# Performance work log

Measured on AMD Instinct MI355X. Metric: run time of the kernel, lower is better.

## Reference

```python
"""One inference step of a hybrid diffusion / flow-matching backbone (DEPTH trunk layers).

Each layer: adaLN modulation (shift/scale/gate from SiLU(cond) through a per-layer linear map),
RMSNorm pre-norm, ONE combined input projection whose columns are partitioned into
  * head group A: windowed grouped-query attention (8 query heads, 2 kv heads, head_dim 64,
    window 128 on either side, learned per-head sink logit, 2-D axial rotary on latent tokens)
  * head group B: bidirectional RG-LRU (Griffin), 8 channel blocks of 64, centred width-4
    depthwise conv, one associative scan per direction with separate gate/decay parameters,
    multiplied by a GeLU gate branch,
concatenated into ONE output projection; gated residual; RMSNorm + modulation; PEER
product-key expert retrieval channel mixer; gated residual. Final RMSNorm.
Context tokens form an un-noised prefix using the same weights, modulated by c_ctx, reading only
context tokens; latent tokens read their window of latent keys plus all context keys in one
softmax, and their RG-LRU scans start from the final context scan state of each direction.

Inputs:
  x_prompt  (BATCH, SEQ, D_MODEL)          context tokens of new requests
  x_sample  (DEC_BATCH, DEC_SEQ, D_MODEL)  noisy latent tokens (grid rows = DEC_SEQ // GRID_W)
  cache_k   (DEC_BATCH, DEPTH, PAST_LEN, N_KV_HEADS, HEAD_DIM)  cached context keys (no rotary)
  cache_v   (DEC_BATCH, DEPTH, PAST_LEN, N_KV_HEADS, HEAD_DIM)  cached context values
  state_rnn (DEC_BATCH, DEPTH, 2, D_RNN)   final context RG-LRU states [forward, backward]
  c         (DEC_BATCH, D_MODEL)           conditioning vector of latent requests
  c_ctx     (D_MODEL,)                     learned context modulation vector
  + weights
Outputs (tuple):
  y_prompt  (BATCH, SEQ, D_MODEL)
  y_sample  (DEC_BATCH, DEC_SEQ, D_MODEL)
  new_k     (BATCH, DEPTH, SEQ, N_KV_HEADS, HEAD_DIM)
  new_v     (BATCH, DEPTH, SEQ, N_KV_HEADS, HEAD_DIM)
  new_rnn   (BATCH, DEPTH, 2, D_RNN)
"""
import functools
import jax, jax.numpy as jnp
from jax import lax

D_MODEL = 1024
BATCH = 32
SEQ = 256
DEPTH = 1
DEC_BATCH = 8
DEC_SEQ = 1024
PAST_LEN = 256

GRID_W = 64
N_HEADS = 8
N_KV_HEADS = 2
HEAD_DIM = 64
GROUP = N_HEADS // N_KV_HEADS
ATTN_W = N_HEADS * HEAD_DIM
KV_W = N_KV_HEADS * HEAD_DIM
WINDOW = 128
ATTN_SCALE = HEAD_DIM ** -0.5
ROPE_BASE = 10000.0
ROPE_PAIRS_AXIS = HEAD_DIM // 4
D_RNN = 512
N_RNN_BLOCKS = 8
RNN_BLOCK = D_RNN // N_RNN_BLOCKS
CONV_W = 4
CONV_LEFT = 2
RG_C = 8.0
D_MIX = ATTN_W + D_RNN
D_IN = ATTN_W + 2 * KV_W + 2 * D_RNN
N_MOD = 6
PEER_HEADS = 8
N_KEYS = 128
N_EXPERTS = N_KEYS * N_KEYS
PEER_DQ = 256
PEER_TOPK = 16
PEER_BLOCK = 128
EPS = 1e-6


def rms_norm(x, g):
    xf = x.astype(jnp.float32)
    y = xf * lax.rsqrt(jnp.mean(xf * xf, axis=-1, keepdims=True) + EPS)
    return (y * g.astype(jnp.float32)).astype(x.dtype)


def modulated_norm(x, g, shift, scale):
    return rms_norm(x, g) * (1 + scale) + shift


def adaln_mods(cvec, w_mod, b_mod):
    m = jnp.einsum('...d,de->...e', jax.nn.silu(cvec), w_mod) + b_mod
    return jnp.split(m, N_MOD, axis=-1)


def centred_dwconv(x, conv_w, conv_b):
    S = x.shape[1]
    xp = jnp.pad(x, ((0, 0), (CONV_LEFT, CONV_W - 1 - CONV_LEFT), (0, 0)))
    y = conv_b
    for j in range(CONV_W):
        y = y + xp[:, j:j + S] * conv_w[j]
    return y


def mixer_inputs(h, w_in, conv_w, conv_b):
    B, S = h.shape[:2]
    p = jnp.einsum('bsd,dp->bsp', h, w_in)
    q, k, v, xr, yg = jnp.split(p, [ATTN_W, ATTN_W + KV_W, ATTN_W + 2 * KV_W, ATTN_W + 2 * KV_W + D_RNN], axis=-1)
    q = q.reshape(B, S, N_HEADS, HEAD_DIM)
    k = k.reshape(B, S, N_KV_HEADS, HEAD_DIM)
    v = v.reshape(B, S, N_KV_HEADS, HEAD_DIM)
    xr = centred_dwconv(xr, conv_w, conv_b)
    return q, k, v, xr, yg


def block_diag(x, w):
    xb = x.reshape(x.shape[:-1] + (N_RNN_BLOCKS, RNN_BLOCK))
    return jnp.einsum('bsnc,ncd->bsnd', xb, w).reshape(x.shape)


def _lin_combine(left, right):
    a1, b1 = left
    a2, b2 = right
    return (a1 * a2, a2 * b1 + b2)


def rglru_direction(xr, w_a, b_a, w_i, b_i, lam, h0, reverse):
    xf = xr.astype(jnp.float32)
    r = jax.nn.sigmoid(block_diag(xf, w_a) + b_a)
    gi = jax.nn.sigmoid(block_diag(xf, w_i) + b_i)
    log_a = -RG_C * r * jax.nn.softplus(-lam.astype(jnp.float32))
    a = jnp.exp(log_a)
    b = jnp.sqrt(-jnp.expm1(2.0 * log_a)) * gi * xf
    a_cum, b_cum = lax.associative_scan(_lin_combine, (a, b), reverse=reverse, axis=1)
    return a_cum * h0[:, None, :].astype(jnp.float32) + b_cum


def rglru_mixer(xr, yg, rg_w_a, rg_b_a, rg_w_i, rg_b_i, rg_lambda, h0_f, h0_b):
    hf = rglru_direction(xr, rg_w_a[0], rg_b_a[0], rg_w_i[0], rg_b_i[0], rg_lambda[0], h0_f, False)
    hb = rglru_direction(xr, rg_w_a[1], rg_b_a[1], rg_w_i[1], rg_b_i[1], rg_lambda[1], h0_b, True)
    o = ((hf + hb) * jax.nn.gelu(yg.astype(jnp.float32))).astype(xr.dtype)
    return o, hf[:, -1], hb[:, 0]


def axial_rope(rows):
    row = jnp.repeat(jnp.arange(rows, dtype=jnp.float32), GRID_W)
    col = jnp.tile(jnp.arange(GRID_W, dtype=jnp.float32), rows)
    inv = ROPE_BASE ** (-jnp.arange(ROPE_PAIRS_AXIS, dtype=jnp.float32) / ROPE_PAIRS_AXIS)
    ang = jnp.concatenate([row[:, None] * inv, col[:, None] * inv], axis=-1)
    return jnp.cos(ang), jnp.sin(ang)


def apply_rope(x, cos, sin):
    xf = x.astype(jnp.float32)
    c = cos[None, :, None, :]
    s = sin[None, :, None, :]
    x1, x2 = xf[..., :HEAD_DIM // 2], xf[..., HEAD_DIM // 2:]
    return jnp.concatenate([x1 * c - x2 * s, x2 * c + x1 * s], axis=-1).astype(x.dtype)


def context_attention(q, k, v, sink):
    B, S = q.shape[:2]
    qg = q.reshape(B, S, N_KV_HEADS, GROUP, HEAD_DIM)
    s = jnp.einsum('bqkgd,bckd->bkgqc', qg, k).astype(jnp.float32) * ATTN_SCALE
    sk = jnp.broadcast_to(sink.astype(jnp.float32).reshape(1, N_KV_HEADS, GROUP, 1, 1), s.shape[:-1] + (1,))
    p = jax.nn.softmax(jnp.concatenate([s, sk], axis=-1), axis=-1)[..., :-1]
    o = jnp.einsum('bkgqc,bckd->bqkgd', p.astype(v.dtype), v)
    return o.reshape(B, S, ATTN_W)


def band_blocks(t, nb):
    B = t.shape[0]
    tp = jnp.pad(t, ((0, 0), (WINDOW, WINDOW), (0, 0), (0, 0))).reshape(B, nb + 2, WINDOW, N_KV_HEADS, HEAD_DIM)
    return jnp.concatenate([tp[:, :-2], tp[:, 1:-1], tp[:, 2:]], axis=2)


def latent_attention(q, k, v, sink, *, cos, sin, k_ctx, v_ctx):
    B, S = q.shape[:2]
    nb = S // WINDOW
    q = apply_rope(q, cos, sin)
    k = apply_rope(k, cos, sin)
    qb = q.reshape(B, nb, WINDOW, N_KV_HEADS, GROUP, HEAD_DIM)
    k_band = band_blocks(k, nb)
    v_band = band_blocks(v, nb)
    s_band = jnp.einsum('bnqkgd,bnckd->bkgnqc', qb, k_band).astype(jnp.float32) * ATTN_SCALE
    s_ctx = jnp.einsum('bnqkgd,bckd->bkgnqc', qb, k_ctx).astype(jnp.float32) * ATTN_SCALE
    blk = jnp.arange(nb)[:, None, None]
    qpos = blk * WINDOW + jnp.arange(WINDOW)[None, :, None]
    kpos = (blk - 1) * WINDOW + jnp.arange(3 * WINDOW)[None, None, :]
    mask = (jnp.abs(qpos - kpos) <= WINDOW) & (kpos >= 0) & (kpos < S)
    s_band = jnp.where(mask, s_band, -jnp.inf)
    sk = jnp.broadcast_to(sink.astype(jnp.float32).reshape(1, N_KV_HEADS, GROUP, 1, 1, 1), s_ctx.shape[:-1] + (1,))
    p = jax.nn.softmax(jnp.concatenate([s_band, s_ctx, sk], axis=-1), axis=-1)
    n_band = 3 * WINDOW
    n_ctx = k_ctx.shape[1]
    p_band = p[..., :n_band].astype(v.dtype)
    p_ctx = p[..., n_band:n_band + n_ctx].astype(v.dtype)
    o = (jnp.einsum('bkgnqc,bnckd->bnqkgd', p_band, v_band)
         + jnp.einsum('bkgnqc,bckd->bnqkgd', p_ctx, v_ctx))
    return o.reshape(B, S, ATTN_W)


def peer(h, w_query, sub_keys, u_tab, v_tab):
    B, S, D = h.shape
    xt = h.reshape((B * S) // PEER_BLOCK, PEER_BLOCK, D)

    def retrieve(xb):
        q = jnp.einsum('td,dhq->thq', xb, w_query)
        q1, q2 = jnp.split(q, 2, axis=-1)
        s1 = jnp.einsum('thq,hkq->thk', q1, sub_keys[:, 0]).astype(jnp.float32)
        s2 = jnp.einsum('thq,hkq->thk', q2, sub_keys[:, 1]).astype(jnp.float32)
        v1, i1 = lax.top_k(s1, PEER_TOPK)
        v2, i2 = lax.top_k(s2, PEER_TOPK)
        cand = (v1[..., :, None] + v2[..., None, :]).reshape(PEER_BLOCK, PEER_HEADS, PEER_TOPK * PEER_TOPK)
        cid = (i1[..., :, None] * N_KEYS + i2[..., None, :]).reshape(PEER_BLOCK, PEER_HEADS, PEER_TOPK * PEER_TOPK)
        best, pos = lax.top_k(cand, PEER_TOPK)
        eid = jnp.take_along_axis(cid, pos, axis=-1)
        g = jax.nn.softmax(best, axis=-1)
        u = jnp.take(u_tab, eid, axis=0)
        act = jax.nn.gelu(jnp.einsum('td,thkd->thk', xb, u).astype(jnp.float32))
        vv = jnp.take(v_tab, eid, axis=0)
        return jnp.einsum('thk,thkd->td', (g * act).astype(vv.dtype), vv)

    return lax.map(retrieve, xt).reshape(B, S, D)


def trunk_layer(x, mods, lw, attend, h0_f, h0_b):
    (g_mix, g_ffn, w_in, conv_w, conv_b, rg_w_a, rg_b_a, rg_w_i, rg_b_i, rg_lambda,
     attn_sink, w_out, pq, psk, pu, pv) = lw
    sh1, sc1, ga1, sh2, sc2, ga2 = mods
    h = modulated_norm(x, g_mix, sh1, sc1)
    q, k, v, xr, yg = mixer_inputs(h, w_in, conv_w, conv_b)
    o_att = attend(q, k, v, attn_sink)
    o_rnn, hf, hb = rglru_mixer(xr, yg, rg_w_a, rg_b_a, rg_w_i, rg_b_i, rg_lambda, h0_f, h0_b)
    mix = jnp.concatenate([o_att, o_rnn.astype(o_att.dtype)], axis=-1)
    x = x + ga1 * jnp.einsum('bsm,md->bsd', mix, w_out)
    h2 = modulated_norm(x, g_ffn, sh2, sc2)
    x = x + ga2 * peer(h2, pq, psk, pu, pv)
    return x, k, v, hf, hb


def setup_inputs(seed: int = 0) -> dict:
    key = jax.random.key(seed)
    ks = jax.random.split(key, 32)
    f32 = jnp.float32
    nrm = lambda k, shape, s: jax.random.normal(k, shape, f32) * s
    a0 = jax.random.uniform(ks[13], (DEPTH, 2, D_RNN), f32, 0.9, 0.999)
    sig = a0 ** (1.0 / RG_C)
    rg_lambda = jnp.log(sig) - jnp.log1p(-sig)
    return {
        "x_prompt": nrm(ks[0], (BATCH, SEQ, D_MODEL), 1.0),
        "x_sample": nrm(ks[1], (DEC_BATCH, DEC_SEQ, D_MODEL), 1.0),
        "cache_k": nrm(ks[2], (DEC_BATCH, DEPTH, PAST_LEN, N_KV_HEADS, HEAD_DIM), 1.0),
        "cache_v": nrm(ks[3], (DEC_BATCH, DEPTH, PAST_LEN, N_KV_HEADS, HEAD_DIM), 1.0),
        "state_rnn": nrm(ks[4], (DEC_BATCH, DEPTH, 2, D_RNN), 0.5),
        "c": nrm(ks[5], (DEC_BATCH, D_MODEL), 1.0),
        "c_ctx": nrm(ks[6], (D_MODEL,), 1.0),
        "w_mod": nrm(ks[7], (DEPTH, D_MODEL, N_MOD * D_MODEL), 0.5 * D_MODEL ** -0.5),
        "b_mod": nrm(ks[8], (DEPTH, N_MOD * D_MODEL), 0.02),
        "g_norm_mix": 1.0 + nrm(ks[9], (DEPTH, D_MODEL), 0.1),
        "g_norm_ffn": 1.0 + nrm(ks[10], (DEPTH, D_MODEL), 0.1),
        "w_in": nrm(ks[11], (DEPTH, D_MODEL, D_IN), D_MODEL ** -0.5),
        "conv_w": nrm(ks[12], (DEPTH, CONV_W, D_RNN), CONV_W ** -0.5),
        "conv_b": nrm(ks[14], (DEPTH, D_RNN), 0.02),
        "rg_w_a": nrm(ks[15], (DEPTH, 2, N_RNN_BLOCKS, RNN_BLOCK, RNN_BLOCK), RNN_BLOCK ** -0.5),
        "rg_b_a": nrm(ks[16], (DEPTH, 2, D_RNN), 0.02),
        "rg_w_i": nrm(ks[17], (DEPTH, 2, N_RNN_BLOCKS, RNN_BLOCK, RNN_BLOCK), RNN_BLOCK ** -0.5),
        "rg_b_i": nrm(ks[18], (DEPTH, 2, D_RNN), 0.02),
        "rg_lambda": rg_lambda,
        "attn_sink": nrm(ks[19], (DEPTH, N_HEADS), 0.5),
        "w_out": nrm(ks[20], (DEPTH, D_MIX, D_MODEL), D_MIX ** -0.5),
        "peer_w_query": nrm(ks[21], (DEPTH, D_MODEL, PEER_HEADS, PEER_DQ), D_MODEL ** -0.5),
        "peer_sub_keys": nrm(ks[22], (DEPTH, PEER_HEADS, 2, N_KEYS, PEER_DQ // 2), (PEER_DQ // 2) ** -0.5),
        "peer_u": nrm(ks[23], (DEPTH, N_EXPERTS, D_MODEL), D_MODEL ** -0.5),
        "peer_v": nrm(ks[24], (DEPTH, N_EXPERTS, D_MODEL), PEER_HEADS ** -0.5),
        "g_final": 1.0 + nrm(ks[25], (D_MODEL,), 0.1),
    }


def reference(x_prompt, x_sample, cache_k, cache_v, state_rnn, c, c_ctx, w_mod, b_mod,
              g_norm_mix, g_norm_ffn, w_in, conv_w, conv_b, rg_w_a, rg_b_a, rg_w_i, rg_b_i,
              rg_lambda, attn_sink, w_out, peer_w_query, peer_sub_keys, peer_u, peer_v, g_final):
    n_lat = x_sample.shape[1]
    rows = n_lat // GRID_W
    cos, sin = axial_rope(rows)
    xp, xs = x_prompt, x_sample
    h_zero = jnp.zeros((x_prompt.shape[0], D_RNN), jnp.float32)
    ks_out, vs_out, hs_out = [], [], []
    for l in range(DEPTH):
        lw = (g_norm_mix[l], g_norm_ffn[l], w_in[l], conv_w[l], conv_b[l], rg_w_a[l], rg_b_a[l],
              rg_w_i[l], rg_b_i[l], rg_lambda[l], attn_sink[l], w_out[l], peer_w_query[l],
              peer_sub_keys[l], peer_u[l], peer_v[l])
        mods_ctx = adaln_mods(c_ctx, w_mod[l], b_mod[l])
        mods_lat = [m[:, None, :] for m in adaln_mods(c, w_mod[l], b_mod[l])]
        xp, k_l, v_l, hf_l, hb_l = trunk_layer(xp, mods_ctx, lw, context_attention, h_zero, h_zero)
        ks_out.append(k_l)
        vs_out.append(v_l)
        hs_out.append(jnp.stack([hf_l, hb_l], axis=1))
        lat_attend = functools.partial(latent_attention, cos=cos, sin=sin,
                                       k_ctx=cache_k[:, l], v_ctx=cache_v[:, l])
        xs, _, _, _, _ = trunk_layer(xs, mods_lat, lw, lat_attend, state_rnn[:, l, 0], state_rnn[:, l, 1])
    y_prompt = rms_norm(xp, g_final)
    y_sample = rms_norm(xs, g_final)
    new_k = jnp.stack(ks_out, axis=1)
    new_v = jnp.stack(vs_out, axis=1)
    new_rnn = jnp.stack(hs_out, axis=1)
    return (y_prompt, y_sample, new_k, new_v, new_rnn)
```

## Files before the change

### kernel.hip

```cpp
#include <hip/hip_runtime.h>
#include <cstdio>
#include <cstdint>

#ifndef MK_DUP
#define MK_DUP -1
#endif
#ifndef MK_DRY_SKIP
#define MK_DRY_SKIP 0
#endif
#ifndef MK_N_LAUNCHES
#define MK_N_LAUNCHES 1
#endif

namespace pg8 {
#define PG8_LAS __attribute__((address_space(3)))
typedef unsigned short bf16_t;
typedef short bf16x8 __attribute__((ext_vector_type(8)));
typedef float f32x4 __attribute__((ext_vector_type(4)));
typedef unsigned u32x4 __attribute__((ext_vector_type(4)));
typedef unsigned u32x2 __attribute__((ext_vector_type(2)));
constexpr int BM = 256, BK = 64, HALF = 128, HTB = HALF * BK * 2, STAGE_BYTES = 8 * HTB, NXCD = 8, WGM = 8;

__host__ __device__ __forceinline__ int lds_byte(int r, int c) { const int st = (r >> 4) * 2 + (c >> 5), rr = r & 15, cc = c & 31, ob = rr * 64 + cc * 2; return st * 1024 + (ob ^ (((ob >> 9) & 1) << 5)); }
__host__ __device__ __forceinline__ void stage_rc(int b, int& R, int& C) { const int st = b / 1024, sb = b % 1024, swz = sb ^ (((sb >> 9) & 1) << 5); R = (st >> 1) * 16 + swz / 64; C = (st & 1) * 32 + (swz % 64) / 2; }
__host__ __device__ __forceinline__ int perm32(int rho) { const int n = rho >> 4, i = rho & 15; return 8 * (i >> 2) + 4 * n + (i & 3); }

struct Unit { int pm, pn; };
struct Gemm { const bf16_t* A; const bf16_t* Bt; int M, N, K; };

struct StaticOrder {
    int nM, nN, nwg, G, c;
    __host__ __device__ void init(int M, int N, int G_, int c_) { nM = M / BM; nN = N / BM; nwg = nM * nN; G = G_; c = c_; }
    __host__ __device__ bool next(int i, Unit& u) const {
        const long L = (long)i * G + c; if (L >= nwg) return false;
        int wgid = (int)L; { const int q = nwg / NXCD, r = nwg % NXCD, xcd = wgid % NXCD, off = wgid / NXCD; wgid = (xcd < r ? xcd * (q + 1) : r * (q + 1) + (xcd - r) * q) + off; }
        const int nig = WGM * nN, gid = wgid / nig, fm = gid * WGM, gsz = (nM - fm) < WGM ? (nM - fm) : WGM;
        u.pm = fm + ((wgid % nig) % gsz); u.pn = (wgid % nig) / gsz; return true;
    }
    __device__ __forceinline__ void a_ready(const Unit&) const {}
    __device__ __forceinline__ void done(const Unit&) const {}
};

__device__ __forceinline__ unsigned cvt_pk_bf16(float lo, float hi) { unsigned r; asm volatile("v_cvt_pk_bf16_f32 %0, %1, %2" : "=v"(r) : "v"(lo), "v"(hi)); return r; }

template <class Epi, class Sched, bool ALIGN_EPI = false, bool SP2 = false>
__device__ __forceinline__ void gemm_phase(PG8_LAS unsigned char* lds, const Gemm g, const Sched& S, const Epi& E) {
    const int tid = threadIdx.x, wid = __builtin_amdgcn_readfirstlane(tid >> 6), lane = tid & 63, wr = wid >> 2, wc = wid & 3, fr = lane & 15, fq = lane >> 4;
    const int K = g.K, nt = K / BK;
    unsigned voffA[2], voffB[2];
#pragma unroll
    for (int i = 0; i < 2; ++i) { int R, C; stage_rc(tid * 16 + i * 8192, R, C); const int Rb = Epi::PERM ? ((R & ~31) + perm32(R & 31)) : R;
        voffA[i] = (unsigned)(R * K + C) * 2u; voffB[i] = (unsigned)(Rb * K + C) * 2u; }
    const size_t kstep = (size_t)(BK * 2);
    const size_t hstep = (size_t)HALF * K * 2;
    const size_t tstep = 2 * hstep;
    const unsigned ldsw = (unsigned)wid * 1024u;
    const int aoff = lds_byte(wr * 64 + fr, fq * 8), boff = lds_byte(wc * 32 + fr, fq * 8);
#define PG8_SA(b, h) (((b) * 2 + (h)) * HTB)
#define PG8_SB(b, h) ((4 + (b) * 2 + (h)) * HTB)
#define PG8_STAGE(bufoff, gbase, voff) do { _Pragma("unroll") for (int _i = 0; _i < 2; ++_i) \
        __builtin_amdgcn_global_load_lds((const unsigned*)((const char*)(gbase) + (voff)[_i]), (PG8_LAS unsigned*)(lds + (bufoff) + ldsw + _i * 8192), 16, 0, 0); } while (0)
#define PG8_LDA(dst, b, h) do { _Pragma("unroll") for (int m = 0; m < 4; ++m) _Pragma("unroll") for (int k = 0; k < 2; ++k) dst[m][k] = *(const PG8_LAS bf16x8*)(lds + PG8_SA(b, h) + aoff + m * 2048 + k * 1024); } while (0)
#define PG8_LDB(dst, b, h) do { _Pragma("unroll") for (int n = 0; n < 2; ++n) _Pragma("unroll") for (int k = 0; k < 2; ++k) dst[n][k] = *(const PG8_LAS bf16x8*)(lds + PG8_SB(b, h) + boff + n * 2048 + k * 1024); } while (0)
#define PG8_MMA(ai, bj, At, Bt) do { __builtin_amdgcn_s_setprio(1); _Pragma("unroll") for (int m = 0; m < 4; ++m) _Pragma("unroll") for (int n = 0; n < 2; ++n) _Pragma("unroll") for (int k = 0; k < 2; ++k) \
        acc[ai][bj][m][n] = __builtin_amdgcn_mfma_f32_16x16x32_bf16(Bt[n][k], At[m][k], acc[ai][bj][m][n], 0, 0, 0); __builtin_amdgcn_s_setprio(0); } while (0)
#define PG8_WAIT_V(n) asm volatile("s_waitcnt vmcnt(" #n ")" ::: "memory")
#define PG8_WAIT_L(n) asm volatile("s_waitcnt lgkmcnt(" #n ")" ::: "memory")
#define PG8_BAR __builtin_amdgcn_s_barrier()
#define PG8_SCHED __builtin_amdgcn_sched_barrier(0)
    Unit cur, nxt; int ui = 0;
    if (!S.next(0, cur)) return;
    f32x4 acc[2][2][4][2];
#pragma unroll
    for (int a = 0; a < 2; ++a)
#pragma unroll
        for (int b = 0; b < 2; ++b)
#pragma unroll
            for (int m = 0; m < 4; ++m)
#pragma unroll
                for (int n = 0; n < 2; ++n) acc[a][b][m][n] = (f32x4){0.f, 0.f, 0.f, 0.f};
    bf16x8 At[4][2], B0[2][2], B1[2][2];
    const char* cA = (const char*)g.A + (size_t)cur.pm * tstep; const char* cB = (const char*)g.Bt + (size_t)cur.pn * tstep;
    S.a_ready(cur);
    if constexpr (SP2) {
        PG8_STAGE(PG8_SB(0, 0), cB, voffB); PG8_STAGE(PG8_SB(0, 1), cB + hstep, voffB); PG8_STAGE(PG8_SA(0, 0), cA, voffA); PG8_STAGE(PG8_SA(0, 1), cA + hstep, voffA);
        if (wr == 1) PG8_BAR;
        PG8_WAIT_V(2); PG8_BAR;
        PG8_STAGE(PG8_SB(1, 0), cB + kstep, voffB); PG8_STAGE(PG8_SA(1, 0), cA + kstep, voffA); PG8_STAGE(PG8_SB(1, 1), cB + hstep + kstep, voffB);
        PG8_WAIT_V(6); PG8_BAR;
    } else {
        PG8_STAGE(PG8_SB(0, 0), cB, voffB); PG8_STAGE(PG8_SA(0, 0), cA, voffA); PG8_STAGE(PG8_SB(0, 1), cB + hstep, voffB); PG8_STAGE(PG8_SA(0, 1), cA + hstep, voffA);
        if (wr == 1) PG8_BAR;
        PG8_WAIT_V(4); PG8_BAR;
        PG8_STAGE(PG8_SB(1, 0), cB + kstep, voffB); PG8_STAGE(PG8_SA(1, 0), cA + kstep, voffA); PG8_STAGE(PG8_SB(1, 1), cB + hstep + kstep, voffB);
        PG8_WAIT_V(6); PG8_BAR;
    }
    for (;;) {
        const bool has_next = S.next(ui + 1, nxt);
        const char* nA = has_next ? (const char*)g.A + (size_t)nxt.pm * tstep : cA; const char* nB = has_next ? (const char*)g.Bt + (size_t)nxt.pn * tstep : cB;
        for (int t = 0; t < nt; t += 2) {
            const bool last = (t == nt - 2);
            const char* a1 = cA + (size_t)(t + 1) * kstep;
            const char* a2 = last ? nA : cA + (size_t)(t + 2) * kstep; const char* b2 = last ? nB : cB + (size_t)(t + 2) * kstep;
            const char* a3 = a2 + kstep; const char* b3 = b2 + kstep;
            if (last && has_next) S.a_ready(nxt);
            if constexpr (SP2) {
            PG8_LDB(B0, 0, 0); PG8_LDB(B1, 0, 1); PG8_SCHED; PG8_LDA(At, 0, 0); PG8_STAGE(PG8_SA(1, 1), a1 + hstep, voffA);
            PG8_WAIT_V(8); PG8_WAIT_L(0); PG8_BAR; PG8_MMA(0, 0, At, B0); PG8_MMA(0, 1, At, B1); PG8_BAR; PG8_SCHED;
            PG8_LDA(At, 0, 1); PG8_STAGE(PG8_SB(0, 0), b2, voffB); PG8_STAGE(PG8_SB(0, 1), b2 + hstep, voffB); PG8_STAGE(PG8_SA(0, 0), a2, voffA);
            PG8_WAIT_V(8); PG8_WAIT_L(0); PG8_BAR; PG8_MMA(1, 0, At, B0); PG8_MMA(1, 1, At, B1); PG8_BAR; PG8_SCHED;
            PG8_LDB(B0, 1, 0); PG8_LDB(B1, 1, 1); PG8_SCHED; PG8_LDA(At, 1, 0); PG8_STAGE(PG8_SA(0, 1), a2 + hstep, voffA);
            PG8_WAIT_V(8); PG8_WAIT_L(0); PG8_BAR; PG8_MMA(0, 0, At, B0); PG8_MMA(0, 1, At, B1); PG8_BAR; PG8_SCHED;
            PG8_LDA(At, 1, 1); PG8_STAGE(PG8_SB(1, 0), b3, voffB); PG8_STAGE(PG8_SB(1, 1), b3 + hstep, voffB); PG8_STAGE(PG8_SA(1, 0), a3, voffA);
            PG8_WAIT_V(8); PG8_WAIT_L(0); PG8_BAR; PG8_MMA(1, 0, At, B0); PG8_MMA(1, 1, At, B1); PG8_BAR; PG8_SCHED;
            } else {
            PG8_LDB(B0, 0, 0); PG8_SCHED; PG8_LDA(At, 0, 0); PG8_STAGE(PG8_SA(1, 1), a1 + hstep, voffA);
            PG8_WAIT_L(8); PG8_BAR; PG8_WAIT_L(0); PG8_MMA(0, 0, At, B0); PG8_BAR; PG8_SCHED;
            PG8_LDB(B1, 0, 1); PG8_STAGE(PG8_SB(0, 0), b2, voffB);
            PG8_BAR; PG8_WAIT_L(0); PG8_MMA(0, 1, At, B1); PG8_BAR;
            PG8_LDA(At, 0, 1); PG8_STAGE(PG8_SA(0, 0), a2, voffA);
            PG8_BAR; PG8_WAIT_L(0); PG8_MMA(1, 0, At, B0); PG8_BAR; PG8_SCHED;
            PG8_STAGE(PG8_SB(0, 1), b2 + hstep, voffB);
            PG8_WAIT_V(6); PG8_BAR; PG8_MMA(1, 1, At, B1); PG8_BAR;
            PG8_LDB(B0, 1, 0); PG8_SCHED; PG8_LDA(At, 1, 0); PG8_STAGE(PG8_SA(0, 1), a2 + hstep, voffA);
            PG8_WAIT_L(8); PG8_BAR; PG8_WAIT_L(0); PG8_MMA(0, 0, At, B0); PG8_BAR; PG8_SCHED;
            PG8_LDB(B1, 1, 1); PG8_STAGE(PG8_SB(1, 0), b3, voffB);
            PG8_BAR; PG8_WAIT_L(0); PG8_MMA(0, 1, At, B1); PG8_BAR;
            PG8_LDA(At, 1, 1); PG8_STAGE(PG8_SA(1, 0), a3, voffA);
            PG8_BAR; PG8_WAIT_L(0); PG8_MMA(1, 0, At, B0); PG8_BAR; PG8_SCHED;
            PG8_STAGE(PG8_SB(1, 1), b3 + hstep, voffB);
            PG8_WAIT_V(6); PG8_BAR; PG8_MMA(1, 1, At, B1); PG8_BAR;
            }
        }
        if constexpr (ALIGN_EPI) { if (wr == 0) PG8_BAR; }
        E(acc, cur, wr, wc, fr, fq); S.done(cur);
        if (!has_next) break;
#pragma unroll
        for (int a = 0; a < 2; ++a)
#pragma unroll
            for (int b = 0; b < 2; ++b)
#pragma unroll
                for (int m = 0; m < 4; ++m)
#pragma unroll
                    for (int n = 0; n < 2; ++n) acc[a][b][m][n] = (f32x4){0.f, 0.f, 0.f, 0.f};
        cur = nxt; cA = nA; cB = nB; ++ui;
        if constexpr (ALIGN_EPI) { if (wr == 1) PG8_BAR; }
    }
    PG8_WAIT_V(0);
    if constexpr (!ALIGN_EPI) { if (wr == 0) PG8_BAR; }
    PG8_BAR;
#undef PG8_SA
#undef PG8_SB
#undef PG8_STAGE
#undef PG8_LDA
#undef PG8_LDB
#undef PG8_MMA
#undef PG8_WAIT_V
#undef PG8_WAIT_L
#undef PG8_BAR
#undef PG8_SCHED
}
}

constexpr int NWAVES = 8;
constexpr int DM = 1024, NTOK = 16384, NCTX = 8192, D_IN = 1792, NMODV = 9, MODW = 6144;
constexpr int SEQ_C = 256, SEQ_L = 1024, NSEQ_C = 32, NSEQ_L = 8;
constexpr int N_PHASES = 8;
constexpr float LOG2E = 1.4426950408889634f;
constexpr float QSCALE = 0.125f * LOG2E;
constexpr float EPS = 1e-6f;

constexpr size_t MiB = 1u << 20, KiB = 1u << 10;
constexpr size_t WS_CTL = 0, CTL_ZERO_BYTES = 64 * KiB;
constexpr size_t WS_MODS = 1 * MiB;
constexpr size_t WS_ROPE = 1 * MiB + 256 * KiB;
constexpr size_t WS_RGW  = 1 * MiB + 512 * KiB;
constexpr size_t WS_CK   = 1 * MiB + 768 * KiB;
constexpr size_t WS_CVT  = 2 * MiB + 256 * KiB;
constexpr size_t WS_WIN  = 3 * MiB;
constexpr size_t WS_WOUT = 7 * MiB;
constexpr size_t WS_WC   = 9 * MiB;
constexpr size_t WS_U    = 16 * MiB;
constexpr size_t WS_SSP  = 14 * MiB;
constexpr size_t WS_BIAS = 15 * MiB;
constexpr size_t WS_SU   = 13 * MiB;
constexpr size_t WS_SV   = 13 * MiB + 64 * KiB;
constexpr size_t WS_V    = 48 * MiB;
constexpr size_t WS_H    = 80 * MiB;
constexpr size_t WS_MIX  = 112 * MiB;
constexpr size_t WS_Q    = 144 * MiB;
constexpr size_t WS_K    = 160 * MiB;
constexpr size_t WS_VT   = 164 * MiB;
constexpr size_t WS_XR   = 168 * MiB;
constexpr size_t WS_YG   = 184 * MiB;
constexpr size_t WS_HF   = 200 * MiB;
constexpr size_t WS_SC   = 144 * MiB;
constexpr size_t WS_END  = 232 * MiB;
constexpr int VT_LAT_OFF = NSEQ_C * 2 * 64 * SEQ_C;

constexpr int CW_BAR = 4096;

constexpr int RING_BYTES = 131072;
constexpr int LDSCTL_OFF = 146944, MISC_OFF = LDSCTL_OFF + 320;
constexpr int LDS_BYTES = 147456;

#define GAS __attribute__((address_space(1)))
#define LAS __attribute__((address_space(3)))
typedef unsigned short bf16;
typedef unsigned v4u __attribute__((ext_vector_type(4)));
typedef unsigned v2u __attribute__((ext_vector_type(2)));
typedef float f32x4 __attribute__((ext_vector_type(4)));
typedef float f32x2 __attribute__((ext_vector_type(2)));
typedef float f32x16 __attribute__((ext_vector_type(16)));
typedef short bf16x8 __attribute__((ext_vector_type(8)));
typedef GAS unsigned gu32;
#define RLX_AGENT __ATOMIC_RELAXED, __HIP_MEMORY_SCOPE_AGENT

__device__ __forceinline__ unsigned f2bf(float f) { unsigned u = __builtin_bit_cast(unsigned, f); return (u + 0x7fffu + ((u >> 16) & 1u)) >> 16; }
typedef float f32x2_t_ __attribute__((ext_vector_type(2))); typedef __bf16 bf16x2_t_ __attribute__((ext_vector_type(2)));
__device__ __forceinline__ unsigned pk2(float lo, float hi) { f32x2_t_ v = {lo, hi}; bf16x2_t_ b = __builtin_convertvector(v, bf16x2_t_); return __builtin_bit_cast(unsigned, b); }
__device__ __forceinline__ float bf2f(unsigned b) { return __builtin_bit_cast(float, b << 16); }
__device__ __forceinline__ float bflo(unsigned w) { return __builtin_bit_cast(float, w << 16); }
__device__ __forceinline__ float bfhi(unsigned w) { return __builtin_bit_cast(float, w & 0xffff0000u); }
__device__ __forceinline__ float sigmoidf_(float x) { return 1.f / (1.f + __expf(-x)); }
__device__ __forceinline__ float gelu_tanh(float x) { const float y = 0.7978845608028654f * (x + 0.044715f * x * x * x); const float e = __expf(2.f * y); return 0.5f * x * (2.f - 2.f / (1.f + e)); }
template <int CTRL> __device__ __forceinline__ float dppf_(float v) { return __builtin_bit_cast(float, __builtin_amdgcn_update_dpp(0, __builtin_bit_cast(int, v), CTRL, 0xf, 0xf, true)); }
__device__ __forceinline__ float xrow16_(float v) {
    unsigned a = __builtin_bit_cast(unsigned, v), b = a; asm volatile("" : "+v"(b));
    const auto r = __builtin_amdgcn_permlane16_swap(a, b, false, false);
    const bool odd = (threadIdx.x & 16) != 0; return __builtin_bit_cast(float, odd ? r[0] : r[1]);
}
__device__ __forceinline__ float xhalf32_(float v) {
    unsigned a = __builtin_bit_cast(unsigned, v), b = a; asm volatile("" : "+v"(b));
    const auto r = __builtin_amdgcn_permlane32_swap(a, b, false, false);
    const bool hi = (threadIdx.x & 32) != 0; return __builtin_bit_cast(float, hi ? r[0] : r[1]);
}
__device__ __forceinline__ float wave_sum(float v) {
    v += dppf_<0xB1>(v); v += dppf_<0x4E>(v); v += dppf_<0x141>(v); v += dppf_<0x140>(v);
    v += xrow16_(v); v += xhalf32_(v); return v;
}
__device__ __forceinline__ float wave_max(float v) {
    v = fmaxf(v, dppf_<0xB1>(v)); v = fmaxf(v, dppf_<0x4E>(v)); v = fmaxf(v, dppf_<0x141>(v)); v = fmaxf(v, dppf_<0x140>(v));
    v = fmaxf(v, xrow16_(v)); v = fmaxf(v, xhalf32_(v)); return v;
}
__device__ __forceinline__ int crow(int r, int hi) { return (r & 3) + 8 * (r >> 2) + 4 * hi; }

#define XB_TMO      128
#define XB_XCNT(j)  (256  + 64 * (j))
#define XB_XSUB(j)  (1280 + 64 * (j))
#define XB_XGEN(j)  (2304 + 64 * (j))
#define XB_TOP      3328
#define XB_TOPGEN   3392
#define XCD_BAR_WORDS 3456
#define XB_SPIN_CAP (1u << 18)
__device__ __forceinline__ unsigned xb_ld(unsigned* p)              { return __hip_atomic_load(p, __ATOMIC_RELAXED, __HIP_MEMORY_SCOPE_AGENT); }
__device__ __forceinline__ unsigned xb_add(unsigned* p, unsigned v) { return __hip_atomic_fetch_add(p, v, __ATOMIC_RELAXED, __HIP_MEMORY_SCOPE_AGENT); }
__device__ __forceinline__ unsigned xb_xcc_id() { return (unsigned)__builtin_amdgcn_s_getreg((3 << 11) | 20) & 0xFu; }
#define XB_SPIN(cond, bar) do { unsigned _sp = 0; while (cond) { __builtin_amdgcn_s_sleep(1); \
    if ((++_sp & 255u) == 0u) { if (xb_ld(&(bar)[XB_TMO])) break; if (_sp > XB_SPIN_CAP) { atomicAdd(&(bar)[XB_TMO], 1u); break; } } } } while (0)
struct XcdBarrier { unsigned* bar; unsigned x; volatile LAS unsigned* st; };
__device__ __forceinline__ XcdBarrier xcd_barrier_post(unsigned* bar, volatile LAS unsigned* st) {
    XcdBarrier b; b.bar = bar; b.x = xb_xcc_id(); b.st = st;
    if (threadIdx.x == 0) (void)xb_add(&bar[XB_XCNT(b.x)], 1u);
    return b;
}
__device__ __forceinline__ void xcd_barrier_complete(unsigned* bar, unsigned x, unsigned& nloc, unsigned& nx) {
    const unsigned G = gridDim.x * gridDim.y * gridDim.z;
    unsigned sum, cnt, mine, sp = 0u;
    for (;;) {
        sum = 0u; cnt = 0u; mine = 0u;
#pragma unroll
        for (unsigned j = 0; j < 16; ++j) { const unsigned c = xb_ld(&bar[XB_XCNT(j)]); sum += c; cnt += (c > 0u) ? 1u : 0u; mine = (j == x) ? c : mine; }
        if (sum == G) break;
        __builtin_amdgcn_s_sleep(1);
        if ((++sp & 255u) == 0u) { if (xb_ld(&bar[XB_TMO])) break; if (sp > XB_SPIN_CAP) { atomicAdd(&bar[XB_TMO], 1u); break; } }
    }
    nloc = mine > 0u ? mine : 1u; nx = cnt > 0u ? cnt : 1u;
}
__device__ __forceinline__ void xcd_barrier(const XcdBarrier& b) {
    asm volatile("s_waitcnt vmcnt(0)" ::: "memory");
    __syncthreads();
    if (threadIdx.x == 0) {
        unsigned* bar = b.bar;
        __builtin_amdgcn_s_waitcnt(0);
        unsigned nloc = b.st[0], nx = b.st[1];
        if (nloc == 0u) { xcd_barrier_complete(bar, b.x, nloc, nx); b.st[0] = nloc; b.st[1] = nx; }
        const unsigned old = xb_add(&bar[XB_XSUB(b.x)], 1u);
        const unsigned gen = old / nloc;
        if (old + 1u == (gen + 1u) * nloc) {
            __builtin_amdgcn_fence(__ATOMIC_RELEASE, "agent");
            asm volatile("s_waitcnt vmcnt(0)" ::: "memory");
            const unsigned og = xb_add(&bar[XB_TOP], 1u);
            const unsigned tg = og / nx;
            if (og + 1u == (tg + 1u) * nx) xb_add(&bar[XB_TOPGEN], 1u);
            else XB_SPIN(xb_ld(&bar[XB_TOPGEN]) == tg, bar);
            __builtin_amdgcn_fence(__ATOMIC_ACQUIRE, "agent");
            xb_add(&bar[XB_XGEN(b.x)], 1u);
            asm volatile("s_waitcnt vmcnt(0)" ::: "memory");
        } else {
            XB_SPIN(xb_ld(&bar[XB_XGEN(b.x)]) == gen, bar);
            __builtin_amdgcn_fence(__ATOMIC_ACQUIRE, "agent");
            asm volatile("s_waitcnt vmcnt(0)" ::: "memory");
        }
    }
    __syncthreads();
}

struct Args { const float* in[26]; float* out; unsigned char* ws; int ph_lo, ph_hi, li, pad; };

struct Frame {
    unsigned char* lds;
    int tid, lane, wave, vcu, G;
    const float* const* in;
    float* out; unsigned char* ws;
};
enum { I_XP = 0, I_XS, I_CK, I_CV, I_SRNN, I_C, I_CCTX, I_WMOD, I_BMOD, I_GMIX, I_GFFN, I_WIN, I_CONVW, I_CONVB, I_RGWA, I_RGBA, I_RGWI, I_RGBI, I_RGLAM, I_SINK, I_WOUT, I_PWQ, I_PSK, I_PU, I_PV, I_GFINAL };
constexpr size_t O_Y = 0, O_NEWK = (size_t)NTOK * DM, O_NEWV = O_NEWK + (size_t)NCTX * 128, O_NEWRNN = O_NEWV + (size_t)NCTX * 128;

__device__ __forceinline__ int mod_index(int tok) { return tok < NCTX ? 0 : 1 + ((tok - NCTX) >> 10); }
__device__ __forceinline__ const float* x_row(const Frame& F, int tok) { return tok < NCTX ? F.in[I_XP] + (size_t)tok * DM : F.in[I_XS] + (size_t)(tok - NCTX) * DM; }

template <class RowMap>
__device__ __forceinline__ void p0_transpose_item(const float* W, int K, int N, bf16* WT, float* scr, int item, int lane, RowMap rowmap, float scale = 1.f) {
    const int nblk = N / 32, kb = item / nblk, nb = item % nblk, k0 = 64 * kb, n0 = 32 * nb;
#pragma unroll 8
    for (int i = 0; i < 32; ++i) { const int kk = 2 * i + (lane >> 5); scr[kk * 33 + (lane & 31)] = W[(size_t)(k0 + kk) * N + n0 + (lane & 31)]; }
    __builtin_amdgcn_s_waitcnt(0xC07F); asm volatile("" ::: "memory");
    const int c = lane & 7;
#pragma unroll
    for (int j = 0; j < 4; ++j) { const int n = (lane >> 3) + 8 * j; const float* s = scr + (8 * c) * 33 + n;
        v4u o; o.x = pk2(s[0 * 33] * scale, s[1 * 33] * scale); o.y = pk2(s[2 * 33] * scale, s[3 * 33] * scale); o.z = pk2(s[4 * 33] * scale, s[5 * 33] * scale); o.w = pk2(s[6 * 33] * scale, s[7 * 33] * scale);
        *(v4u*)(WT + (size_t)rowmap(n0 + n) * K + k0 + 8 * c) = o; }
    __builtin_amdgcn_s_waitcnt(0xC07F); asm volatile("" ::: "memory");
}
struct MapId { __device__ __forceinline__ int operator()(int n) const { return n; } };
struct MapWin { __device__ __forceinline__ int operator()(int n) const { if (n >= 640) return n; const int hb = n & ~63, o = n & 63; return hb + ((o & 31) << 1) + (o >> 5); } };

__device__ __forceinline__ void p0_phase(Frame& F) {
    float* ldsf = (float*)F.lds;
    const int tid = F.tid, lane = F.lane, wave = F.wave, v = F.vcu;
    if (v < 192) {
        for (int i = tid; i < NMODV * DM; i += 512) { const int j = i >> 10, d = i & 1023; const float c = (j == 0) ? F.in[I_CCTX][d] : F.in[I_C][(j - 1) * DM + d]; ldsf[i] = c * sigmoidf_(c); }
        __syncthreads();
        const int e0 = 32 * v, c4 = tid & 7, kq = tid >> 3;
        float acc[NMODV][4];
#pragma unroll
        for (int j = 0; j < NMODV; ++j) { acc[j][0] = 0.f; acc[j][1] = 0.f; acc[j][2] = 0.f; acc[j][3] = 0.f; }
        const float* wm = F.in[I_WMOD] + e0 + 4 * c4;
#pragma unroll 4
        for (int kk = 0; kk < 16; ++kk) { const int k = kq * 16 + kk; const f32x4 w = *(const f32x4*)(wm + (size_t)k * MODW);
#pragma unroll
            for (int j = 0; j < NMODV; ++j) { const float s = ldsf[j * DM + k]; acc[j][0] += s * w[0]; acc[j][1] += s * w[1]; acc[j][2] += s * w[2]; acc[j][3] += s * w[3]; } }
#pragma unroll
        for (int j = 0; j < NMODV; ++j)
#pragma unroll
            for (int i = 0; i < 4; ++i) { float a = acc[j][i]; a += __shfl_xor(a, 8); a += __shfl_xor(a, 16); a += __shfl_xor(a, 32); acc[j][i] = a; }
        float* red = ldsf + NMODV * DM;
        if (lane < 8) {
#pragma unroll
            for (int j = 0; j < NMODV; ++j)
#pragma unroll
                for (int i = 0; i < 4; ++i) red[(wave * NMODV + j) * 32 + 4 * c4 + i] = acc[j][i];
        }
        __syncthreads();
        if (tid < NMODV * 32) { const int j = tid >> 5, col = tid & 31; float s = F.in[I_BMOD][e0 + col];
#pragma unroll
            for (int w = 0; w < 8; ++w) s += red[(w * NMODV + j) * 32 + col];
            ((float*)(F.ws + WS_MODS))[j * MODW + e0 + col] = s; }
        __syncthreads();
    }
    if (v < 256) {
        const int hh = v >> 4, dt = v & 15, d0 = 64 * dt;
        float* At = ldsf;
        float* Bkt = ldsf + 128 * 64;
        const float* wq = F.in[I_PWQ] + hh * 128;
        const float* sk = F.in[I_PSK] + (size_t)hh * 128 * 128;
#pragma unroll
        for (int i = 0; i < 4; ++i) { const int f = tid + 512 * i, d = f & 63, q4 = f >> 6; const f32x4 a = *(const f32x4*)(wq + (size_t)(d0 + d) * 2048 + 4 * q4);
            At[(4 * q4 + 0) * 64 + d] = a[0]; At[(4 * q4 + 1) * 64 + d] = a[1]; At[(4 * q4 + 2) * 64 + d] = a[2]; At[(4 * q4 + 3) * 64 + d] = a[3]; }
#pragma unroll
        for (int i = 0; i < 8; ++i) { const int f = tid + 512 * i, key = f & 127, q4 = f >> 7; const f32x4 b = *(const f32x4*)(sk + (size_t)key * 128 + 4 * q4);
            Bkt[(4 * q4 + 0) * 128 + key] = b[0]; Bkt[(4 * q4 + 1) * 128 + key] = b[1]; Bkt[(4 * q4 + 2) * 128 + key] = b[2]; Bkt[(4 * q4 + 3) * 128 + key] = b[3]; }
        __syncthreads();
        const int dg = tid & 15, kg = tid >> 4;
        float acc[4][4];
#pragma unroll
        for (int i = 0; i < 4; ++i)
#pragma unroll
            for (int j = 0; j < 4; ++j) acc[i][j] = 0.f;
#pragma unroll 4
        for (int q = 0; q < 128; ++q) { const f32x4 a = *(const f32x4*)(At + q * 64 + 4 * dg); const f32x4 b = *(const f32x4*)(Bkt + q * 128 + 4 * kg);
#pragma unroll
            for (int i = 0; i < 4; ++i)
#pragma unroll
                for (int j = 0; j < 4; ++j) acc[i][j] += a[i] * b[j]; }
        bf16* WcT = (bf16*)(F.ws + WS_WC);
#pragma unroll
        for (int j = 0; j < 4; ++j) { v2u o; o.x = pk2(acc[0][j], acc[1][j]); o.y = pk2(acc[2][j], acc[3][j]);
            *(v2u*)(WcT + (size_t)(hh * 128 + 4 * kg + j) * DM + d0 + 4 * dg) = o; }
        __syncthreads();
    }
    const int gw = v * NWAVES + wave, NGW = F.G * NWAVES;
    float* scr = ldsf + wave * 4096;
    {
        constexpr int I_IN = (DM / 64) * (D_IN / 32), I_OUT = (DM / 64) * (DM / 32), I_RG = 32 * 2;
        constexpr int NIT = I_IN + I_OUT + I_RG;
        for (int it = gw; it < NIT; it += NGW) {
            int r = it;
            if (r < I_IN) { p0_transpose_item(F.in[I_WIN], DM, D_IN, (bf16*)(F.ws + WS_WIN), scr, r, lane, MapWin()); continue; } r -= I_IN;
            if (r < I_OUT) { p0_transpose_item(F.in[I_WOUT], DM, DM, (bf16*)(F.ws + WS_WOUT), scr, r, lane, MapId()); continue; } r -= I_OUT;
            { const int mm = r >> 1, sub = r & 1, dir = mm >> 4, n = (mm >> 1) & 7, gate = mm & 1;
              const float* src = (gate ? F.in[I_RGWI] : F.in[I_RGWA]) + (size_t)(dir * 8 + n) * 4096;
              bf16* dst = (bf16*)(F.ws + WS_RGW) + (size_t)((dir * 8 + n) * 2 + gate) * 4096;
              p0_transpose_item(src, 64, 64, dst, scr, sub, lane, MapId(), -LOG2E); }
        }
    }
    for (int it0 = 4 * gw; it0 < 2 * 16384; it0 += 4 * NGW) {
        f32x4 a[4][4];
#pragma unroll
        for (int r = 0; r < 4; ++r) { const int it = it0 + r, tb = it >> 14, row = it & 16383;
            const float* src = (tb ? F.in[I_PV] : F.in[I_PU]) + (size_t)row * DM + 16 * lane;
#pragma unroll
            for (int j = 0; j < 4; ++j) a[r][j] = *(const f32x4*)(src + 4 * j); }
        float am[4];
#pragma unroll
        for (int r = 0; r < 4; ++r) { float m = 0.f;
#pragma unroll
            for (int j = 0; j < 4; ++j) m = fmaxf(m, fmaxf(fmaxf(fabsf(a[r][j][0]), fabsf(a[r][j][1])), fmaxf(fabsf(a[r][j][2]), fabsf(a[r][j][3]))));
            am[r] = m; }
#pragma unroll
        for (int r = 0; r < 4; ++r) am[r] = wave_max(am[r]);
#pragma unroll
        for (int r = 0; r < 4; ++r) { const int it = it0 + r, tb = it >> 14, row = it & 16383;
            if (tb) {
                const float inv = am[r] > 0.f ? 7.f / am[r] : 0.f;
                v2u o2;
#pragma unroll
                for (int h = 0; h < 2; ++h) { unsigned w = 0;
#pragma unroll
                    for (int c = 0; c < 8; ++c) { int q = (int)rintf(a[r][2 * h + (c >> 2)][c & 3] * inv); q = q > 7 ? 7 : (q < -7 ? -7 : q); w |= ((unsigned)((c & 1) ? q : q + 8) & 0xfu) << (4 * c); }
                    o2[h] = w; }
                *(v2u*)(F.ws + WS_V + (size_t)row * (DM / 2) + 8 * lane) = o2;
                if (lane == 0) ((float*)(F.ws + WS_SV))[row] = am[r] * (1.f / 7.f);
            } else {
                const float inv = am[r] > 0.f ? 7.f / am[r] : 0.f;
                v2u o2;
#pragma unroll
                for (int h = 0; h < 2; ++h) { unsigned w = 0;
#pragma unroll
                    for (int c = 0; c < 8; ++c) { int q = (int)rintf(a[r][2 * h + (c >> 2)][c & 3] * inv); q = q > 7 ? 7 : (q < -7 ? -7 : q); w |= ((unsigned)q & 0xfu) << (4 * c); }
                    o2[h] = w; }
                *(v2u*)(F.ws + WS_U + (size_t)row * (DM / 2) + 8 * lane) = o2;
                if (lane == 0) ((float*)(F.ws + WS_SU))[row] = am[r] * (1.f / 7.f);
            } }
    }
    const int gt = v * 512 + tid, NGT = F.G * 512;
    for (int e = gt; e < 8 * 256 * 128; e += NGT) {
        const int c = e & 127, bp = e >> 7, kvh = c >> 6, p = c & 63, old = (p & 1) ? 32 + (p >> 1) : (p >> 1);
        ((bf16*)(F.ws + WS_CK))[e] = (bf16)f2bf(F.in[I_CK][(size_t)bp * 128 + kvh * 64 + old]);
    }
    for (int e = gt; e < 8 * 256 * 128; e += NGT) {
        const int pos = e & 255, d = (e >> 8) & 63, kvh = (e >> 14) & 1, b = e >> 15;
        ((bf16*)(F.ws + WS_CVT))[e] = (bf16)f2bf(F.in[I_CV][(size_t)(b * 256 + pos) * 128 + kvh * 64 + d]);
    }
    for (int e = gt; e < 1024 * 32; e += NGT) {
        const int s = e >> 5, i = e & 31, row = s >> 6, col = s & 63;
        const float inv = powf(10000.0f, -(float)(i & 15) / 16.0f);
        const float ang = (i < 16 ? (float)row : (float)col) * inv;
        f32x2 cs; cs.x = cosf(ang); cs.y = sinf(ang);
        ((f32x2*)(F.ws + WS_ROPE))[e] = cs;
    }
}

__device__ __forceinline__ void bias_items(Frame& F) {
    const int gw = F.vcu * NWAVES + F.wave, NGW = F.G * NWAVES, lane = F.lane;
    const float* mods = (const float*)(F.ws + WS_MODS); const bf16* WcT = (const bf16*)(F.ws + WS_WC); float* BIAS = (float*)(F.ws + WS_BIAS);
    for (int n = gw; n < 2048; n += NGW) {
        const v4u a = *(const v4u*)(WcT + (size_t)n * DM + 16 * lane), b = *(const v4u*)(WcT + (size_t)n * DM + 16 * lane + 8);
        float w[16];
        w[0] = bflo(a.x); w[1] = bfhi(a.x); w[2] = bflo(a.y); w[3] = bfhi(a.y); w[4] = bflo(a.z); w[5] = bfhi(a.z); w[6] = bflo(a.w); w[7] = bfhi(a.w);
        w[8] = bflo(b.x); w[9] = bfhi(b.x); w[10] = bflo(b.y); w[11] = bfhi(b.y); w[12] = bflo(b.z); w[13] = bfhi(b.z); w[14] = bflo(b.w); w[15] = bfhi(b.w);
#pragma unroll 1
        for (int j = 0; j < NMODV; ++j) { const float* sh = mods + (size_t)j * MODW + 3 * DM + 16 * lane; float d = 0.f;
#pragma unroll
            for (int q = 0; q < 4; ++q) { const f32x4 v = *(const f32x4*)(sh + 4 * q); d += v[0] * w[4 * q] + v[1] * w[4 * q + 1] + v[2] * w[4 * q + 2] + v[3] * w[4 * q + 3]; }
            d = wave_sum(d); if (lane == 0) BIAS[j * 2048 + n] = d; }
    }
}
__device__ __forceinline__ void norm_phase(Frame& F, int which) {
    const int gw = F.vcu * NWAVES + F.wave, NGW = F.G * NWAVES, lane = F.lane;
    const float* mods = (const float*)(F.ws + WS_MODS);
    const float* g = F.in[which ? I_GFFN : I_GMIX];
    bf16* H = (bf16*)(F.ws + WS_H);
    for (int tok = gw; tok < NTOK; tok += NGW) {
        const float* xr = which ? F.out + O_Y + (size_t)tok * DM : x_row(F, tok);
        const float* mv = mods + (size_t)mod_index(tok) * MODW + (which ? 3 * DM : 0);
        f32x4 v[4]; float ss = 0.f;
#pragma unroll
        for (int j = 0; j < 4; ++j) { v[j] = *(const f32x4*)(xr + 256 * j + 4 * lane); ss += (v[j][0] * v[j][0] + v[j][1] * v[j][1]) + (v[j][2] * v[j][2] + v[j][3] * v[j][3]); }
        const float rstd = 1.f / sqrtf(wave_sum(ss) * (1.f / DM) + EPS);
#pragma unroll
        for (int j = 0; j < 4; ++j) { const int e = 256 * j + 4 * lane;
            const f32x4 gg = *(const f32x4*)(g + e), sh = *(const f32x4*)(mv + e), sc = *(const f32x4*)(mv + DM + e);
            f32x4 o;
#pragma unroll
            for (int i = 0; i < 4; ++i) o[i] = v[j][i] * rstd * gg[i] * (1.f + sc[i]) + sh[i];
            v2u w; w.x = pk2(o[0], o[1]); w.y = pk2(o[2], o[3]); *(v2u*)(H + (size_t)tok * DM + e) = w; }
    }
}

struct EpiInProj {
    static constexpr bool PERM = true;
    bf16 *q, *k, *vT, *xr, *yg; float *newk, *newv; const f32x4* rope4;
    __device__ __forceinline__ void operator()(const f32x4 (&acc)[2][2][4][2], const pg8::Unit& u, int wr, int wc, int fr, int fq) const {
        const bool lat = u.pm >= 32;
        const int pn = u.pn;
#pragma unroll
        for (int ai = 0; ai < 2; ++ai)
#pragma unroll
            for (int m = 0; m < 4; ++m) {
                const int row = u.pm * 256 + ai * 128 + wr * 64 + m * 16 + fr;
                const int pos = lat ? ((row - NCTX) & 1023) : (row & 255);
#pragma unroll
                for (int bj = 0; bj < 2; ++bj) {
                    const int c = pn * 256 + bj * 128 + wc * 32 + 8 * fq;
                    f32x4 v0 = acc[ai][bj][m][0], v1 = acc[ai][bj][m][1];
                    if (pn < 2 || (pn == 2 && bj == 0)) {
                        const int i = (c & 63) >> 1;
                        if (lat) { const f32x4 cs0 = rope4[(pos * 32 + i) >> 1], cs1 = rope4[((pos * 32 + i) >> 1) + 1];
                            const float a0 = v0[0] * cs0[0] - v0[1] * cs0[1], a1 = v0[1] * cs0[0] + v0[0] * cs0[1];
                            const float b0 = v0[2] * cs0[2] - v0[3] * cs0[3], b1 = v0[3] * cs0[2] + v0[2] * cs0[3];
                            const float c0 = v1[0] * cs1[0] - v1[1] * cs1[1], c1 = v1[1] * cs1[0] + v1[0] * cs1[1];
                            const float d0 = v1[2] * cs1[2] - v1[3] * cs1[3], d1 = v1[3] * cs1[2] + v1[2] * cs1[3];
                            v0[0] = a0; v0[1] = a1; v0[2] = b0; v0[3] = b1; v1[0] = c0; v1[1] = c1; v1[2] = d0; v1[3] = d1; }
                        if (pn < 2) { v4u w; w.x = pk2(v0[0] * QSCALE, v0[1] * QSCALE); w.y = pk2(v0[2] * QSCALE, v0[3] * QSCALE); w.z = pk2(v1[0] * QSCALE, v1[1] * QSCALE); w.w = pk2(v1[2] * QSCALE, v1[3] * QSCALE);
                            *(v4u*)(q + (size_t)row * 512 + c) = w; }
                        else { const int kc = c - 512; v4u w; w.x = pk2(v0[0], v0[1]); w.y = pk2(v0[2], v0[3]); w.z = pk2(v1[0], v1[1]); w.w = pk2(v1[2], v1[3]); *(v4u*)(k + (size_t)row * 128 + kc) = w;
                            if (!lat) { float* nk = newk + (size_t)row * 128 + (kc & 64) + i; f32x4 lo; lo[0] = v0[0]; lo[1] = v0[2]; lo[2] = v1[0]; lo[3] = v1[2]; f32x4 hi; hi[0] = v0[1]; hi[1] = v0[3]; hi[2] = v1[1]; hi[3] = v1[3];
                                *(f32x4*)nk = lo; *(f32x4*)(nk + 32) = hi; } }
                    } else if (pn == 2) {
                        const int vc = c - 640, kvh = vc >> 6, d = vc & 63;
                        if (!lat) { *(f32x4*)(newv + (size_t)row * 128 + vc) = v0; *(f32x4*)(newv + (size_t)row * 128 + vc + 4) = v1; }
                        bf16* vp; int S;
                        if (!lat) { S = SEQ_C; vp = vT + ((size_t)((row >> 8) * 2 + kvh) * 64 + d) * SEQ_C + pos; }
                        else { S = SEQ_L; vp = vT + VT_LAT_OFF + ((size_t)(((row - NCTX) >> 10) * 2 + kvh) * 64 + d) * SEQ_L + pos; }
                        vp[0] = (bf16)f2bf(v0[0]); vp[S] = (bf16)f2bf(v0[1]); vp[2 * S] = (bf16)f2bf(v0[2]); vp[3 * S] = (bf16)f2bf(v0[3]);
                        vp[4 * S] = (bf16)f2bf(v1[0]); vp[5 * S] = (bf16)f2bf(v1[1]); vp[6 * S] = (bf16)f2bf(v1[2]); vp[7 * S] = (bf16)f2bf(v1[3]);
                    } else {
                        v4u w; w.x = pk2(v0[0], v0[1]); w.y = pk2(v0[2], v0[3]); w.z = pk2(v1[0], v1[1]); w.w = pk2(v1[2], v1[3]);
                        if (pn < 5) *(v4u*)(xr + (size_t)row * 512 + (c - 768)) = w; else *(v4u*)(yg + (size_t)row * 512 + (c - 1280)) = w;
                    }
                }
            }
    }
};
struct EpiOutProj {
    static constexpr bool PERM = true;
    const float *xp, *xs, *mods, *gffn; float* x1; bf16* ap; float* ssp;
    __device__ __forceinline__ void operator()(const f32x4 (&acc)[2][2][4][2], const pg8::Unit& u, int wr, int wc, int fr, int fq) const {
        const int mi = u.pm < 32 ? 0 : 1 + ((u.pm - 32) >> 2);
        const float* mv = mods + (size_t)mi * MODW;
        const int row0 = u.pm * 256 + wr * 64 + fr;
        const float* xbase = (u.pm < 32 ? xp : xs - (size_t)NCTX * DM) + (size_t)row0 * DM;
        float ssq[2][4];
#pragma unroll
        for (int ai = 0; ai < 2; ++ai)
#pragma unroll
            for (int m = 0; m < 4; ++m) ssq[ai][m] = 0.f;
#pragma unroll
        for (int bj = 0; bj < 2; ++bj) {
            const int c = u.pn * 256 + bj * 128 + wc * 32 + 8 * fq;
            const f32x4 gv0 = *(const f32x4*)(mv + 2 * DM + c), gv1 = *(const f32x4*)(mv + 2 * DM + c + 4);
            const f32x4 g20 = *(const f32x4*)(gffn + c) * (1.f + *(const f32x4*)(mv + 4 * DM + c)), g21 = *(const f32x4*)(gffn + c + 4) * (1.f + *(const f32x4*)(mv + 4 * DM + c + 4));
#pragma unroll
            for (int h4 = 0; h4 < 4; ++h4) {
                const int ai = h4 >> 1;
                f32x4 xv[2][2];
#pragma unroll
                for (int mm = 0; mm < 2; ++mm) { const float* xr = xbase + (size_t)(ai * 128 + (2 * (h4 & 1) + mm) * 16) * DM + c; xv[mm][0] = *(const f32x4*)xr; xv[mm][1] = *(const f32x4*)(xr + 4); }
                asm volatile("" ::: "memory");
#pragma unroll
                for (int mm = 0; mm < 2; ++mm) {
                    const int m = 2 * (h4 & 1) + mm;
                    const size_t off = (size_t)(row0 + ai * 128 + m * 16) * DM + c;
                    const f32x4 o0 = xv[mm][0] + gv0 * acc[ai][bj][m][0], o1 = xv[mm][1] + gv1 * acc[ai][bj][m][1];
                    *(f32x4*)(x1 + off) = o0; *(f32x4*)(x1 + off + 4) = o1;
                    ssq[ai][m] += ((o0[0] * o0[0] + o0[1] * o0[1]) + (o0[2] * o0[2] + o0[3] * o0[3])) + ((o1[0] * o1[0] + o1[1] * o1[1]) + (o1[2] * o1[2] + o1[3] * o1[3]));
                    const f32x4 t0 = o0 * g20, t1 = o1 * g21; v4u w; w.x = pk2(t0[0], t0[1]); w.y = pk2(t0[2], t0[3]); w.z = pk2(t1[0], t1[1]); w.w = pk2(t1[2], t1[3]);
                    *(v4u*)(ap + off) = w;
                }
                asm volatile("" ::: "memory");
            }
        }
#pragma unroll
        for (int ai = 0; ai < 2; ++ai)
#pragma unroll
            for (int m = 0; m < 4; ++m) { float v = ssq[ai][m]; v += __shfl_xor(v, 16); v += __shfl_xor(v, 32);
                if (fq == 0) ssp[(size_t)(row0 + ai * 128 + m * 16) * 16 + u.pn * 4 + wc] = v; }
    }
};
struct EpiScores {
    static constexpr bool PERM = true;
    bf16* sc; const float* ssp; const float* bias;
    __device__ __forceinline__ void operator()(const f32x4 (&acc)[2][2][4][2], const pg8::Unit& u, int wr, int wc, int fr, int fq) const {
        const int mi = u.pm < 32 ? 0 : 1 + ((u.pm - 32) >> 2);
        const int row0 = u.pm * 256 + wr * 64 + fr;
        f32x4 b0[2], b1[2];
#pragma unroll
        for (int bj = 0; bj < 2; ++bj) { const int c = u.pn * 256 + bj * 128 + wc * 32 + 8 * fq; b0[bj] = *(const f32x4*)(bias + (size_t)mi * 2048 + c); b1[bj] = *(const f32x4*)(bias + (size_t)mi * 2048 + c + 4); }
#pragma unroll
        for (int h2 = 0; h2 < 4; ++h2) {
            const int ai = h2 >> 1;
            f32x4 sp[2][4];
#pragma unroll
            for (int mm = 0; mm < 2; ++mm)
#pragma unroll
                for (int q = 0; q < 4; ++q) sp[mm][q] = *((const f32x4*)(ssp + (size_t)(row0 + ai * 128 + (2 * (h2 & 1) + mm) * 16) * 16) + q);
            asm volatile("" ::: "memory");
#pragma unroll
            for (int mm = 0; mm < 2; ++mm) {
                const int m = 2 * (h2 & 1) + mm;
                const int row = row0 + ai * 128 + m * 16;
                const float ss = ((sp[mm][0][0] + sp[mm][0][1]) + (sp[mm][0][2] + sp[mm][0][3])) + ((sp[mm][1][0] + sp[mm][1][1]) + (sp[mm][1][2] + sp[mm][1][3]))
                               + ((sp[mm][2][0] + sp[mm][2][1]) + (sp[mm][2][2] + sp[mm][2][3])) + ((sp[mm][3][0] + sp[mm][3][1]) + (sp[mm][3][2] + sp[mm][3][3]));
                const float rstd = 1.f / sqrtf(ss * (1.f / DM) + EPS);
#pragma unroll
                for (int bj = 0; bj < 2; ++bj) {
                    const int c = u.pn * 256 + bj * 128 + wc * 32 + 8 * fq;
                    const f32x4 v0 = acc[ai][bj][m][0] * rstd + b0[bj], v1 = acc[ai][bj][m][1] * rstd + b1[bj];
                    v4u w; w.x = pk2(v0[0], v0[1]); w.y = pk2(v0[2], v0[3]); w.z = pk2(v1[0], v1[1]); w.w = pk2(v1[2], v1[3]);
                    *(v4u*)(sc + (size_t)row * 2048 + c) = w;
                }
            }
            asm volatile("" ::: "memory");
        }
    }
};

__device__ __forceinline__ void attn_unit(Frame& F, bool lat, int seq, int kvh, int qt) {
    const int tid = F.tid, lane = F.lane, wave = F.wave, r32 = lane & 31, hi = lane >> 5;
    const int g = wave >> 1, qs = wave & 1, head = kvh * 4 + g;
    const int S = lat ? SEQ_L : SEQ_C, tokbase = lat ? NCTX + seq * SEQ_L : seq * SEQ_C;
    const int q0 = qt * 64, qpos = q0 + 32 * qs + r32;
    const bf16* Q = (const bf16*)(F.ws + WS_Q); const bf16* Kb = (const bf16*)(F.ws + WS_K); const bf16* VT = (const bf16*)(F.ws + WS_VT);
    const bf16* CK = (const bf16*)(F.ws + WS_CK); const bf16* CVT = (const bf16*)(F.ws + WS_CVT);
    unsigned char* ldsK = F.lds; unsigned char* ldsV = F.lds + 8192;
    bf16x8 qf[4];
    { const bf16* qp = Q + (size_t)(tokbase + qpos) * 512 + head * 64;
#pragma unroll
      for (int ks = 0; ks < 4; ++ks) qf[ks] = *(const bf16x8*)(qp + 16 * ks + 8 * hi); }
    const float sinkl = F.in[I_SINK][head] * LOG2E;
    float mrun = sinkl, lrun = (hi == 0) ? 1.f : 0.f;
    f32x16 o0, o1;
#pragma unroll
    for (int r = 0; r < 16; ++r) { o0[r] = 0.f; o1[r] = 0.f; }
    int tlo, thi;
    if (lat) { tlo = (q0 >= 128 ? q0 - 128 : 0) >> 6; thi = ((q0 + 192 < S ? q0 + 192 : S)) >> 6; } else { tlo = 0; thi = 4; }
    const int nband = thi - tlo, ntile = nband + (lat ? 4 : 0);
    const int key_t = tid >> 3, ch_t = tid & 7;
    v4u kv, vv;
#define AT_LOAD(t_) do { const int tt_ = (t_); const bf16* kptr; const bf16* vptr; int vstride; \
        if (tt_ < nband) { const int kb_ = (tlo + tt_) * 64; kptr = Kb + (size_t)(tokbase + kb_) * 128 + kvh * 64; \
            vptr = VT + (lat ? (size_t)VT_LAT_OFF + (size_t)((seq * 2 + kvh) * 64) * SEQ_L : (size_t)((seq * 2 + kvh) * 64) * SEQ_C) + kb_; vstride = S; } \
        else { const int tc = tt_ - nband; kptr = CK + (size_t)(seq * 256 + tc * 64) * 128 + kvh * 64; vptr = CVT + (size_t)((seq * 2 + kvh) * 64) * 256 + tc * 64; vstride = 256; } \
        kv = *(const v4u*)(kptr + (size_t)key_t * 128 + ch_t * 8); vv = *(const v4u*)(vptr + (size_t)key_t * vstride + ch_t * 8); } while (0)
    AT_LOAD(0);
    for (int t = 0; t < ntile; ++t) {
        const bool band = t < nband;
        const int kbase = band ? (tlo + t) * 64 : 0;
        __syncthreads();
        *(v4u*)(ldsK + key_t * 128 + ((ch_t ^ (key_t & 7)) * 16)) = kv;
        *(v4u*)(ldsV + key_t * 128 + ((ch_t ^ (key_t & 7)) * 16)) = vv;
        __syncthreads();
        f32x16 p0, p1;
#pragma unroll
        for (int r = 0; r < 16; ++r) { p0[r] = 0.f; p1[r] = 0.f; }
#pragma unroll
        for (int ks = 0; ks < 4; ++ks) {
            const int sw = ((2 * ks + hi) ^ (r32 & 7)) * 16;
            const bf16x8 a0 = *(const bf16x8*)(ldsK + r32 * 128 + sw);
            const bf16x8 a1 = *(const bf16x8*)(ldsK + (32 + r32) * 128 + sw);
            p0 = __builtin_amdgcn_mfma_f32_32x32x16_bf16(a0, qf[ks], p0, 0, 0, 0);
            p1 = __builtin_amdgcn_mfma_f32_32x32x16_bf16(a1, qf[ks], p1, 0, 0, 0);
        }
        if (t + 1 < ntile) AT_LOAD(t + 1);
        if (band && lat && (kbase < q0 + 63 - 128 || kbase + 63 > q0 + 128)) {
#pragma unroll
            for (int r = 0; r < 16; ++r) { const int kp = kbase + crow(r, hi); int d0 = qpos - kp; d0 = d0 < 0 ? -d0 : d0; int d1 = qpos - kp - 32; d1 = d1 < 0 ? -d1 : d1;
                if (d0 > 128) p0[r] = -INFINITY; if (d1 > 128) p1[r] = -INFINITY; }
        }
        float tm = p0[0];
#pragma unroll
        for (int r = 1; r < 16; ++r) tm = fmaxf(tm, p0[r]);
#pragma unroll
        for (int r = 0; r < 16; ++r) tm = fmaxf(tm, p1[r]);
        tm = fmaxf(tm, __shfl_xor(tm, 32));
        const float mn = fmaxf(mrun, tm), alpha = __builtin_amdgcn_exp2f(mrun - mn); mrun = mn;
        float ls = 0.f;
#pragma unroll
        for (int r = 0; r < 16; ++r) { p0[r] = __builtin_amdgcn_exp2f(p0[r] - mn); p1[r] = __builtin_amdgcn_exp2f(p1[r] - mn); ls += p0[r] + p1[r]; o0[r] *= alpha; o1[r] *= alpha; }
        lrun = lrun * alpha + ls;
        bf16x8 pf[4];
#pragma unroll
        for (int s = 0; s < 2; ++s) {
            v4u w0, w1;
            w0.x = pk2(p0[8 * s + 0], p0[8 * s + 1]); w0.y = pk2(p0[8 * s + 2], p0[8 * s + 3]); w0.z = pk2(p0[8 * s + 4], p0[8 * s + 5]); w0.w = pk2(p0[8 * s + 6], p0[8 * s + 7]);
            w1.x = pk2(p1[8 * s + 0], p1[8 * s + 1]); w1.y = pk2(p1[8 * s + 2], p1[8 * s + 3]); w1.z = pk2(p1[8 * s + 4], p1[8 * s + 5]); w1.w = pk2(p1[8 * s + 6], p1[8 * s + 7]);
            pf[s] = __builtin_bit_cast(bf16x8, w0); pf[2 + s] = __builtin_bit_cast(bf16x8, w1);
        }
#pragma unroll
        for (int s4 = 0; s4 < 4; ++s4) {
#pragma unroll
            for (int dt = 0; dt < 2; ++dt) {
                const int d = 32 * dt + r32;
                const v2u lo = *(const v2u*)(ldsV + d * 128 + (((2 * s4) ^ (d & 7)) * 16) + 8 * hi);
                const v2u hi2 = *(const v2u*)(ldsV + d * 128 + (((2 * s4 + 1) ^ (d & 7)) * 16) + 8 * hi);
                v4u vf4; vf4.x = lo.x; vf4.y = lo.y; vf4.z = hi2.x; vf4.w = hi2.y;
                const bf16x8 vf = __builtin_bit_cast(bf16x8, vf4);
                if (dt == 0) o0 = __builtin_amdgcn_mfma_f32_32x32x16_bf16(vf, pf[s4], o0, 0, 0, 0);
                else o1 = __builtin_amdgcn_mfma_f32_32x32x16_bf16(vf, pf[s4], o1, 0, 0, 0);
            }
        }
    }
    const float ltot = lrun + __shfl_xor(lrun, 32), inv = 1.f / ltot;
    bf16* mix = (bf16*)(F.ws + WS_MIX) + (size_t)(tokbase + qpos) * DM + head * 64;
#pragma unroll
    for (int g4 = 0; g4 < 4; ++g4) {
        v2u w; w.x = pk2(o0[4 * g4] * inv, o0[4 * g4 + 1] * inv); w.y = pk2(o0[4 * g4 + 2] * inv, o0[4 * g4 + 3] * inv);
        *(v2u*)(mix + 8 * g4 + 4 * hi) = w;
        v2u w2; w2.x = pk2(o1[4 * g4] * inv, o1[4 * g4 + 1] * inv); w2.y = pk2(o1[4 * g4 + 2] * inv, o1[4 * g4 + 3] * inv);
        *(v2u*)(mix + 32 + 8 * g4 + 4 * hi) = w2;
    }
    __syncthreads();
}

constexpr int RL_HALF = 49152;
constexpr int RL_XCB = 32768;
constexpr int RL_AGG = 98304;
constexpr int RL_CARRY = RL_AGG + 8192;
constexpr int RL_CW = RL_CARRY + 512;
constexpr int RL_WG = RL_CW + 1280;
static_assert(RL_WG + 32768 <= LDSCTL_OFF, "RNN LDS map");
__device__ __forceinline__ float fsigmoid(float x) { return __builtin_amdgcn_rcpf(1.f + __expf(-x)); }
__device__ __forceinline__ float gelu_fast(float x) { const float y = 0.7978845608028654f * (x + 0.044715f * x * x * x); const float e = __expf(2.f * y); return x - x * __builtin_amdgcn_rcpf(1.f + e); }

template <bool REV>
__device__ __forceinline__ void scan_prep(const float (&a)[16], const float (&b)[16], int h, float (&Apre)[4], float (&Bpre)[4], float& At, float& Bt) {
    float Ao[4], Bo[4], Ap[4], Bp[4];
#pragma unroll
    for (int g = 0; g < 4; ++g) { float A = 1.f, B = 0.f;
#pragma unroll
        for (int ii = 0; ii < 4; ++ii) { const int r = 4 * g + (REV ? 3 - ii : ii); B = a[r] * B + b[r]; A = a[r] * A; }
        Ao[g] = A; Bo[g] = B; }
#pragma unroll
    for (int g = 0; g < 4; ++g) { Ap[g] = __shfl_xor(Ao[g], 32); Bp[g] = __shfl_xor(Bo[g], 32); }
    const bool ownfirst = REV ? (h == 1) : (h == 0);
    float Ac = 1.f, Bc = 0.f;
#pragma unroll
    for (int gi = 0; gi < 4; ++gi) { const int g = REV ? 3 - gi : gi;
        const float A1 = ownfirst ? Ao[g] : Ap[g], B1 = ownfirst ? Bo[g] : Bp[g], A2 = ownfirst ? Ap[g] : Ao[g], B2 = ownfirst ? Bp[g] : Bo[g];
        const float Ac1 = A1 * Ac, Bc1 = A1 * Bc + B1;
        Apre[g] = ownfirst ? Ac : Ac1; Bpre[g] = ownfirst ? Bc : Bc1;
        Ac = A2 * Ac1; Bc = A2 * Bc1 + B2; }
    At = Ac; Bt = Bc;
}
template <bool REV>
__device__ __forceinline__ void scan_finish(const float (&a)[16], const float (&b)[16], const float (&Apre)[4], const float (&Bpre)[4], float hin, float* hp, int hi) {
#pragma unroll
    for (int g = 0; g < 4; ++g) { float hc = Apre[g] * hin + Bpre[g];
#pragma unroll
        for (int ii = 0; ii < 4; ++ii) { const int r = 4 * g + (REV ? 3 - ii : ii); hc = a[r] * hc + b[r]; hp[(size_t)crow(r, hi) * 512] = hc; } }
}

template <bool REV>
__device__ __forceinline__ void rnn_dir(Frame& F, bool lat, int seq, int n) {
    const int lane = F.lane, w4 = F.wave & 3, r32 = lane & 31, hi = lane >> 5, dirh = REV ? 1 : 0;
    const int S = lat ? SEQ_L : SEQ_C, tokbase = lat ? NCTX + seq * SEQ_L : seq * SEQ_C, nchunk = S / 128;
    unsigned char* hb = F.lds + dirh * RL_HALF;
    float* XC32 = (float*)hb; unsigned char* XCB = hb + RL_XCB;
    f32x2* AGG = (f32x2*)(F.lds + RL_AGG) + dirh * 256; float* CARRY = (float*)(F.lds + RL_CARRY) + dirh * 64; const float* CW = (const float*)(F.lds + RL_CW);
    const unsigned char* WG = F.lds + RL_WG + dirh * 16384;
    const bf16* XR = (const bf16*)(F.ws + WS_XR) + (size_t)tokbase * 512 + n * 64;
    float* HX = (float*)(F.ws + (REV ? WS_H : WS_HF)) + (size_t)tokbase * 512 + n * 64;
    const int t = F.tid & 255, c8 = t & 7, tg = t >> 3;
    float ba[2], bi[2], sp8[2];
#pragma unroll
    for (int chh = 0; chh < 2; ++chh) { const int pe = dirh * 512 + n * 64 + chh * 32 + r32; ba[chh] = -LOG2E * F.in[I_RGBA][pe]; bi[chh] = -LOG2E * F.in[I_RGBI][pe];
        const float nl = -F.in[I_RGLAM][pe]; sp8[chh] = -8.f * LOG2E * (nl > 20.f ? nl : log1pf(__expf(nl))); }
    v4u xin[7];
#define RL_XLOAD(c0_) do { _Pragma("unroll") for (int i = 0; i < 7; ++i) { const int pos = (c0_) + 4 * tg - 2 + i; \
        xin[i] = (pos >= 0 && pos < S) ? *(const v4u*)(XR + (size_t)pos * 512 + 8 * c8) : (v4u){0u, 0u, 0u, 0u}; } } while (0)
    RL_XLOAD((REV ? nchunk - 1 : 0) * 128);
    float newcarry[2] = {0.f, 0.f};
    const bool last_tile = REV ? (w4 == 0) : (w4 == 3);
#pragma unroll 1
    for (int k = 0; k < nchunk; ++k) {
        const int c0 = (REV ? nchunk - 1 - k : k) * 128;
        {
            const f32x4 b0 = *(const f32x4*)(CW + 256 + 8 * c8), b1 = *(const f32x4*)(CW + 256 + 8 * c8 + 4);
            f32x4 wt0[4], wt1[4];
#pragma unroll
            for (int tap = 0; tap < 4; ++tap) { wt0[tap] = *(const f32x4*)(CW + tap * 64 + 8 * c8); wt1[tap] = *(const f32x4*)(CW + tap * 64 + 8 * c8 + 4); }
#pragma unroll
            for (int i = 0; i < 4; ++i) {
                f32x4 y0 = b0, y1 = b1;
#pragma unroll
                for (int tap = 0; tap < 4; ++tap) { const v4u x = xin[i + tap];
                    y0[0] += wt0[tap][0] * bflo(x.x); y0[1] += wt0[tap][1] * bfhi(x.x); y0[2] += wt0[tap][2] * bflo(x.y); y0[3] += wt0[tap][3] * bfhi(x.y);
                    y1[0] += wt1[tap][0] * bflo(x.z); y1[1] += wt1[tap][1] * bfhi(x.z); y1[2] += wt1[tap][2] * bflo(x.w); y1[3] += wt1[tap][3] * bfhi(x.w); }
                const int tk = 4 * tg + i;
                *(f32x4*)(XC32 + tk * 64 + 8 * c8) = y0; *(f32x4*)(XC32 + tk * 64 + 8 * c8 + 4) = y1;
                v4u w; w.x = pk2(y0[0], y0[1]); w.y = pk2(y0[2], y0[3]); w.z = pk2(y1[0], y1[1]); w.w = pk2(y1[2], y1[3]);
                *(v4u*)(XCB + tk * 128 + ((c8 ^ (tk & 7)) * 16)) = w; }
        }
        if (k + 1 < nchunk) RL_XLOAD((REV ? nchunk - 2 - k : k + 1) * 128);
        __syncthreads();
        if (k > 0 && last_tile && hi == 0) { CARRY[r32] = newcarry[0]; CARRY[32 + r32] = newcarry[1]; }
        const int tkA = 32 * w4 + r32;
#pragma unroll
        for (int chh = 0; chh < 2; ++chh) {
            const int che = chh * 32 + r32;
            float av[16], bv[16], Apre[4], Bpre[4];
            {
                f32x16 ga, gi;
#pragma unroll
                for (int r = 0; r < 16; ++r) { ga[r] = 0.f; gi[r] = 0.f; }
#pragma unroll
                for (int ks = 0; ks < 4; ++ks) {
                    const bf16x8 af = *(const bf16x8*)(XCB + tkA * 128 + (((2 * ks + hi) ^ (tkA & 7)) * 16));
                    const bf16x8 wa = *(const bf16x8*)(WG + che * 128 + (((2 * ks + hi) ^ (che & 7)) * 16));
                    const bf16x8 wi = *(const bf16x8*)(WG + 8192 + che * 128 + (((2 * ks + hi) ^ (che & 7)) * 16));
                    ga = __builtin_amdgcn_mfma_f32_32x32x16_bf16(af, wa, ga, 0, 0, 0);
                    gi = __builtin_amdgcn_mfma_f32_32x32x16_bf16(af, wi, gi, 0, 0, 0);
                }
#pragma unroll
                for (int r = 0; r < 16; ++r) { const int tk2 = 32 * w4 + crow(r, hi); const float x = XC32[tk2 * 64 + che];
                    const float rg = __builtin_amdgcn_rcpf(1.f + __builtin_amdgcn_exp2f(ga[r] + ba[chh])), ig = __builtin_amdgcn_rcpf(1.f + __builtin_amdgcn_exp2f(gi[r] + bi[chh])), a = __builtin_amdgcn_exp2f(rg * sp8[chh]);
                    av[r] = a; bv[r] = __builtin_amdgcn_sqrtf(fmaxf(1.f - a * a, 0.f)) * ig * x;
                    if ((r & 3) == 3) __builtin_amdgcn_sched_barrier(0); }
                float At, Bt;
                scan_prep<REV>(av, bv, hi, Apre, Bpre, At, Bt);
                if (hi == 0) { f32x2 ab; ab.x = At; ab.y = Bt; AGG[chh * 512 + w4 * 64 + che] = ab; }
            }
            __syncthreads();
            {
                float hin = CARRY[che];
                if (!REV) { for (int t2 = 0; t2 < w4; ++t2) { const f32x2 ab = AGG[chh * 512 + t2 * 64 + che]; hin = ab.x * hin + ab.y; } }
                else { for (int t2 = 3; t2 > w4; --t2) { const f32x2 ab = AGG[chh * 512 + t2 * 64 + che]; hin = ab.x * hin + ab.y; } }
                scan_finish<REV>(av, bv, Apre, Bpre, hin, HX + (size_t)(c0 + 32 * w4) * 512 + che, hi);
                if (last_tile) { const f32x2 ab = AGG[chh * 512 + w4 * 64 + che]; newcarry[chh] = ab.x * hin + ab.y; }
            }
        }
    }
#undef RL_XLOAD
    if (!lat && last_tile && hi == 0) { float* o = F.out + O_NEWRNN + (size_t)(seq * 2 + dirh) * 512 + n * 64; o[r32] = newcarry[0]; o[32 + r32] = newcarry[1]; }
}

__device__ __forceinline__ void rnn_unit(Frame& F, bool lat, int seq, int n) {
    const int tid = F.tid;
    const int S = lat ? SEQ_L : SEQ_C, tokbase = lat ? NCTX + seq * SEQ_L : seq * SEQ_C;
    __syncthreads();
    { float* CW = (float*)(F.lds + RL_CW); float* CARRY = (float*)(F.lds + RL_CARRY);
      if (tid < 320) CW[tid] = tid < 256 ? F.in[I_CONVW][(tid >> 6) * 512 + n * 64 + (tid & 63)] : F.in[I_CONVB][n * 64 + (tid - 256)];
      if (tid < 128) CARRY[tid] = lat ? F.in[I_SRNN][(size_t)(seq * 2 + (tid >> 6)) * 512 + n * 64 + (tid & 63)] : 0.f;
      const bf16* rgw = (const bf16*)(F.ws + WS_RGW);
#pragma unroll
      for (int i = 0; i < 4; ++i) { const int q = tid + 512 * i, ch = q & 7, d = (q >> 3) & 63, gate = (q >> 9) & 1, dir = q >> 10;
          const v4u w = *(const v4u*)(rgw + (size_t)((dir * 8 + n) * 2 + gate) * 4096 + d * 64 + ch * 8);
          *(v4u*)(F.lds + RL_WG + dir * 16384 + gate * 8192 + d * 128 + ((ch ^ (d & 7)) * 16)) = w; } }
    __syncthreads();
    if (F.wave < 4) rnn_dir<false>(F, lat, seq, n); else rnn_dir<true>(F, lat, seq, n);
    __syncthreads();
    { const int c4 = tid & 15, tk = tid >> 4;
      const float* HF = (const float*)(F.ws + WS_HF) + (size_t)tokbase * 512 + n * 64 + 4 * c4;
      const float* HB = (const float*)(F.ws + WS_H) + (size_t)tokbase * 512 + n * 64 + 4 * c4;
      const bf16* YG = (const bf16*)(F.ws + WS_YG) + (size_t)tokbase * 512 + n * 64 + 4 * c4;
      bf16* MIX = (bf16*)(F.ws + WS_MIX) + (size_t)tokbase * DM + 512 + n * 64 + 4 * c4;
      for (int t0 = tk; t0 < S; t0 += 32) {
          const f32x4 a = *(const f32x4*)(HF + (size_t)t0 * 512), b = *(const f32x4*)(HB + (size_t)t0 * 512); const v2u y = *(const v2u*)(YG + (size_t)t0 * 512);
          v2u o; o.x = pk2((a[0] + b[0]) * gelu_fast(bflo(y.x)), (a[1] + b[1]) * gelu_fast(bfhi(y.x))); o.y = pk2((a[2] + b[2]) * gelu_fast(bflo(y.y)), (a[3] + b[3]) * gelu_fast(bfhi(y.y)));
          *(v2u*)(MIX + (size_t)t0 * DM) = o; } }
    __syncthreads();
}

#ifndef MK_P3_TYPES
#define MK_P3_TYPES 15
#endif
__device__ __forceinline__ void p3_phase(Frame& F, int types = 15) {
    const int v = F.vcu;
#pragma unroll 1
    for (int i = 0; i < 832; ++i) {
        int type, idx;
        if (F.G == 256) {
            if (v < 64) { if (i > 0) break; type = 0; idx = v; }
            else { if (i >= 6) break; const int j = v - 64, sl = i >> 1, rep = i & 1; type = 1 + sl;
                const bool extra = sl == 0 ? (j < 64) : (sl == 1 ? (j >= 64 && j < 128) : (j >= 128));
                if (rep && !extra) continue; idx = rep ? 192 + (j - 64 * sl) : j; }
        } else { const int it = v + i * F.G; if (it >= 832) break;
            if (it < 64) { type = 0; idx = it; } else if (it < 320) { type = 1; idx = it - 64; } else if (it < 576) { type = 2; idx = it - 320; } else { type = 3; idx = it - 576; } }
        if (!((types >> type) & 1)) continue;
        const bool lat = type < 2;
        Frame L = F; asm volatile("" : "+v"(L.tid)); L.lane = L.tid & 63;
        asm volatile("" : "+s"(L.ws), "+s"(L.out));
        if ((type & 1) == 0) rnn_unit(L, lat, idx >> 3, idx & 7);
        else { if (lat) attn_unit(L, true, idx >> 5, (idx >> 4) & 1, idx & 15); else attn_unit(L, false, idx >> 3, (idx >> 2) & 1, idx & 3); }
    }
}

__device__ __forceinline__ unsigned key16(unsigned b, unsigned idx) { const unsigned s = (b & 0x8000u) ? (~b & 0xffffu) : (b | 0x8000u); return (s << 16) | idx; }
__device__ __forceinline__ float keyval16(unsigned k) { const unsigned s = k >> 16; const unsigned b = (s & 0x8000u) ? (s & 0x7fffu) : (~s & 0xffffu); return bf2f(b); }
__device__ __forceinline__ unsigned sortable32(float f) { const unsigned u = __builtin_bit_cast(unsigned, f); return (u & 0x80000000u) ? ~u : (u | 0x80000000u); }
template <int CTRL> __device__ __forceinline__ unsigned dppu(unsigned v) { return (unsigned)__builtin_amdgcn_update_dpp(0, (int)v, CTRL, 0xf, 0xf, true); }
template <int CTRL> __device__ __forceinline__ float dppf(float v) { return __builtin_bit_cast(float, __builtin_amdgcn_update_dpp(0, __builtin_bit_cast(int, v), CTRL, 0xf, 0xf, true)); }
__device__ __forceinline__ unsigned umax_(unsigned a, unsigned b) { return a > b ? a : b; }
__device__ __forceinline__ unsigned umin_(unsigned a, unsigned b) { return a < b ? a : b; }
__device__ __forceinline__ unsigned rowmax16u(unsigned x) { x = umax_(x, dppu<0xB1>(x)); x = umax_(x, dppu<0x4E>(x)); x = umax_(x, dppu<0x141>(x)); x = umax_(x, dppu<0x140>(x)); return x; }
__device__ __forceinline__ float rowmax16f(float x) { x = fmaxf(x, dppf<0xB1>(x)); x = fmaxf(x, dppf<0x4E>(x)); x = fmaxf(x, dppf<0x141>(x)); x = fmaxf(x, dppf<0x140>(x)); return x; }
__device__ __forceinline__ float rowsum16f(float x) { x += dppf<0xB1>(x); x += dppf<0x4E>(x); x += dppf<0x141>(x); x += dppf<0x140>(x); return x; }
__device__ __forceinline__ int rowsum16i(int x) { x += (int)dppu<0xB1>((unsigned)x); x += (int)dppu<0x4E>((unsigned)x); x += (int)dppu<0x141>((unsigned)x); x += (int)dppu<0x140>((unsigned)x); return x; }
#define CEX(a, b) do { const unsigned _h = umax_(a, b), _l = umin_(a, b); a = _h; b = _l; } while (0)

#ifndef P7_NCH
#define P7_NCH 8
#endif
constexpr int P7_CSH = (P7_NCH == 4 ? 12 : (P7_NCH == 8 ? 11 : (P7_NCH == 16 ? 10 : 9)));
constexpr int P7_WL = 16384;
constexpr int P7_TL = 0, P7_TE = 1024, P7_TG = 3072, P7_LE = 5120, P7_LG = 7168, P7_LSU = 9216, P7_LQ = 11264, P7_H2Q = 12160, P7_HST = 16256;
static_assert(P7_LQ + 512 <= P7_H2Q && (P7_H2Q % 16) == 0 && P7_HST + 16 <= P7_WL && P7_WL * 8 <= RING_BYTES, "P7 LDS map");

__device__ __forceinline__ float tkval(unsigned k) { return __builtin_bit_cast(float, k & 0xffff0000u); }
#define TKX(a, b) do { unsigned hi_, lo_; asm("v_max_f32 %0, %1, %2" : "=v"(hi_) : "v"(a), "v"(b)); asm("v_min_f32 %0, %1, %2" : "=v"(lo_) : "v"(a), "v"(b)); a = hi_; b = lo_; } while (0)
#define TK_SORT16(c) do { TKX(c[0], c[1]); TKX(c[2], c[3]); TKX(c[0], c[2]); TKX(c[1], c[3]); TKX(c[1], c[2]); TKX(c[4], c[5]); TKX(c[6], c[7]); TKX(c[4], c[6]); TKX(c[5], c[7]); TKX(c[5], c[6]); TKX(c[0], c[4]); TKX(c[2], c[6]); TKX(c[2], c[4]); TKX(c[1], c[5]); TKX(c[3], c[7]); TKX(c[3], c[5]); TKX(c[1], c[2]); TKX(c[3], c[4]); TKX(c[5], c[6]); TKX(c[8], c[9]); TKX(c[10], c[11]); TKX(c[8], c[10]); TKX(c[9], c[11]); TKX(c[9], c[10]); TKX(c[12], c[13]); TKX(c[14], c[15]); TKX(c[12], c[14]); TKX(c[13], c[15]); TKX(c[13], c[14]); TKX(c[8], c[12]); TKX(c[10], c[14]); TKX(c[10], c[12]); TKX(c[9], c[13]); TKX(c[11], c[15]); TKX(c[11], c[13]); TKX(c[9], c[10]); TKX(c[11], c[12]); TKX(c[13], c[14]); TKX(c[0], c[8]); TKX(c[4], c[12]); TKX(c[4], c[8]); TKX(c[2], c[10]); TKX(c[6], c[14]); TKX(c[6], c[10]); TKX(c[2], c[4]); TKX(c[6], c[8]); TKX(c[10], c[12]); TKX(c[1], c[9]); TKX(c[5], c[13]); TKX(c[5], c[9]); TKX(c[3], c[11]); TKX(c[7], c[15]); TKX(c[7], c[11]); TKX(c[3], c[5]); TKX(c[7], c[9]); TKX(c[11], c[13]); TKX(c[1], c[2]); TKX(c[3], c[4]); TKX(c[5], c[6]); TKX(c[7], c[8]); TKX(c[9], c[10]); TKX(c[11], c[12]); TKX(c[13], c[14]); } while (0)
#define TK_BITONIC16(c) do { TKX(c[0], c[8]); TKX(c[1], c[9]); TKX(c[2], c[10]); TKX(c[3], c[11]); TKX(c[4], c[12]); TKX(c[5], c[13]); TKX(c[6], c[14]); TKX(c[7], c[15]); TKX(c[0], c[4]); TKX(c[1], c[5]); TKX(c[2], c[6]); TKX(c[3], c[7]); TKX(c[8], c[12]); TKX(c[9], c[13]); TKX(c[10], c[14]); TKX(c[11], c[15]); TKX(c[0], c[2]); TKX(c[1], c[3]); TKX(c[4], c[6]); TKX(c[5], c[7]); TKX(c[8], c[10]); TKX(c[9], c[11]); TKX(c[12], c[14]); TKX(c[13], c[15]); TKX(c[0], c[1]); TKX(c[2], c[3]); TKX(c[4], c[5]); TKX(c[6], c[7]); TKX(c[8], c[9]); TKX(c[10], c[11]); TKX(c[12], c[13]); TKX(c[14], c[15]); } while (0)
__device__ __forceinline__ void topk_stage1(const bf16* SC, int tok0, int lane, unsigned* TL4) {
    const v4u* src = (const v4u*)(SC + (size_t)(tok0 + (lane >> 4)) * 2048 + (lane & 15) * 128);
    unsigned T[16];
#pragma unroll
    for (int ch = 0; ch < 8; ++ch) {
        const v4u r0 = src[2 * ch], r1 = src[2 * ch + 1];
        unsigned c[16];
#pragma unroll
        for (int m = 0; m < 4; ++m) { c[2 * m] = (r0[m] << 16) | (unsigned)(16 * ch + 2 * m); c[2 * m + 1] = (r0[m] & 0xffff0000u) | (unsigned)(16 * ch + 2 * m + 1);
                                      c[8 + 2 * m] = (r1[m] << 16) | (unsigned)(16 * ch + 8 + 2 * m); c[8 + 2 * m + 1] = (r1[m] & 0xffff0000u) | (unsigned)(16 * ch + 8 + 2 * m + 1); }
        TK_SORT16(c);
        if (ch == 0) {
#pragma unroll
            for (int i = 0; i < 16; ++i) T[i] = c[i];
        } else {
#pragma unroll
            for (int i = 0; i < 16; ++i) { unsigned m_; asm("v_max_f32 %0, %1, %2" : "=v"(m_) : "v"(T[i]), "v"(c[15 - i])); T[i] = m_; }
            TK_BITONIC16(T);
        }
    }
    v4u* dst = (v4u*)(TL4 + lane * 16);
#pragma unroll
    for (int q = 0; q < 4; ++q) { v4u o; o.x = T[4 * q]; o.y = T[4 * q + 1]; o.z = T[4 * q + 2]; o.w = T[4 * q + 3]; dst[q] = o; }
}
#define TK_POP4(C, KEEP, it) do { const unsigned m_ = rowmax16u(C[0]); const bool w_ = C[0] == m_; C[0] = w_ ? C[1] : C[0]; C[1] = w_ ? C[2] : C[1]; C[2] = w_ ? C[3] : C[2]; C[3] = w_ ? 0u : C[3]; KEEP = (k == (it)) ? m_ : KEEP; } while (0)
__device__ __forceinline__ void topk_stage2(const unsigned* TL, int lane, const unsigned ctabp, int* oute, float* outg) {
    const int k = lane & 15, row = lane >> 4;
    unsigned ca[4], cb[4];
    const unsigned* LAa = TL + (2 * row) * 16; const unsigned* LBa = TL + (2 * row + 1) * 16;
    const unsigned* LAb = TL + (2 * (4 + row)) * 16; const unsigned* LBb = TL + (2 * (4 + row) + 1) * 16;
#pragma unroll
    for (int s = 0; s < 4; ++s) { const int ij = (int)((ctabp >> (8 * s)) & 0xffu); const bool valid = ij != 255; const int i = (ij >> 4) & 15, j = ij & 15;
        const float sa = tkval(LAa[i]) + tkval(LBa[j]), sb = tkval(LAb[i]) + tkval(LBb[j]);
        ca[s] = valid ? ((sortable32(sa) & 0xffffff00u) | (unsigned)(i * 16 + j)) : 0u; cb[s] = valid ? ((sortable32(sb) & 0xffffff00u) | (unsigned)(i * 16 + j)) : 0u; }
    CEX(ca[0], ca[1]); CEX(ca[2], ca[3]); CEX(ca[0], ca[2]); CEX(ca[1], ca[3]); CEX(ca[1], ca[2]);
    CEX(cb[0], cb[1]); CEX(cb[2], cb[3]); CEX(cb[0], cb[2]); CEX(cb[1], cb[3]); CEX(cb[1], cb[2]);
    unsigned keepa = 0, keepb = 0;
#pragma unroll
    for (int it = 0; it < 16; ++it) { TK_POP4(ca, keepa, it); TK_POP4(cb, keepb, it); }
    {
        const unsigned kaa = LAa[(keepa >> 4) & 15], kba = LBa[keepa & 15], kab = LAb[(keepb >> 4) & 15], kbb = LBb[keepb & 15];
        const float bva = tkval(kaa) + tkval(kba), bvb = tkval(kab) + tkval(kbb);
        const float mxa = rowmax16f(bva), mxb = rowmax16f(bvb); const float exa = __expf(bva - mxa), exb = __expf(bvb - mxb); const float sma = rowsum16f(exa), smb = rowsum16f(exb);
        oute[lane] = (int)((kaa & 127u) * 128u + (kba & 127u)); outg[lane] = exa / sma;
        oute[64 + lane] = (int)((kab & 127u) * 128u + (kbb & 127u)); outg[64 + lane] = exb / smb;
    }
}
#undef TK_POP4

__device__ __forceinline__ void gl16x4(v4u (&r)[4], unsigned voff, const unsigned char* b0, const unsigned char* b1, const unsigned char* b2, const unsigned char* b3) {
    asm volatile("s_nop 4\n\tglobal_load_dwordx4 %0, %4, %5\n\tglobal_load_dwordx4 %1, %4, %6\n\tglobal_load_dwordx4 %2, %4, %7\n\tglobal_load_dwordx4 %3, %4, %8"
                 : "=&v"(r[0]), "=&v"(r[1]), "=&v"(r[2]), "=&v"(r[3]) : "v"(voff), "s"(b0), "s"(b1), "s"(b2), "s"(b3) : "memory");
}
#define P7_VMWAIT(N, R) asm volatile("s_waitcnt vmcnt(" #N ")" : "+v"(R[0]), "+v"(R[1]), "+v"(R[2]), "+v"(R[3]) :: "memory")
__device__ __forceinline__ int mbcnt64(unsigned long long m) { return (int)__builtin_amdgcn_mbcnt_hi((unsigned)(m >> 32), __builtin_amdgcn_mbcnt_lo((unsigned)m, 0u)); }
__device__ __forceinline__ int rfl(int v) { return __builtin_amdgcn_readfirstlane(v); }
__device__ __forceinline__ float rflf(float v) { return __builtin_bit_cast(float, __builtin_amdgcn_readfirstlane(__builtin_bit_cast(int, v))); }

__device__ __forceinline__ void p7_phase(Frame& F, bool dry) {
    const int lane0 = F.lane, wave = F.wave;
    if (dry && (MK_DRY_SKIP & 16) && wave >= 4) return;
    unsigned char* wl = F.lds + wave * P7_WL;
    int* TE = (int*)(wl + P7_TE); float* TG = (float*)(wl + P7_TG);
    float* LG = (float*)(wl + P7_LG); float* LSU = (float*)(wl + P7_LSU); unsigned char* H2Q = wl + P7_H2Q; float* HST = (float*)(wl + P7_HST);
    const bf16* SC = (const bf16*)(F.ws + WS_SC); const bf16* H2 = (const bf16*)(F.ws + WS_H);
    const unsigned char* U8 = F.ws + WS_U; const unsigned char* V8 = F.ws + WS_V;
    const float* SU = (const float*)(F.ws + WS_SU); const float* SV = (const float*)(F.ws + WS_SV);
    const float* mods = (const float*)(F.ws + WS_MODS); const float* SSP = (const float*)(F.ws + WS_SSP);
    unsigned ctabp = 0;
#pragma unroll
    for (int s = 0; s < 4; ++s) { const int c = 16 * s + (lane0 & 15); int i, j;
        if (c < 16) { i = 0; j = c; } else if (c < 24) { i = 1; j = c - 16; } else if (c < 29) { i = 2; j = c - 24; } else if (c < 33) { i = 3; j = c - 29; } else if (c < 36) { i = 4; j = c - 33; }
        else if (c < 38) { i = 5; j = c - 36; } else if (c < 40) { i = 6; j = c - 38; } else if (c < 42) { i = 7; j = c - 40; } else if (c < 50) { i = c - 34; j = 0; } else { i = -1; j = 0; }
        ctabp |= (unsigned)(i < 0 ? 255 : i * 16 + j) << (8 * s); }
    const int ntg = NTOK / (F.G * NWAVES * 4);
#pragma unroll 1
    for (int tg = 0; tg < ntg; ++tg) {
        const int tok0 = (F.vcu * ntg + tg) * (NWAVES * 4) + wave * 4;
        int lane = F.lane; asm volatile("" : "+v"(lane));
        {
            unsigned* TL4 = (unsigned*)(wl + P7_LE);
            topk_stage1(SC, tok0, lane, TL4);
            v4u ch0, ch1, nh0, nh1;
#define P7_TLOAD(H0, H1, tk) do { H0 = *(const v4u*)(H2 + (size_t)(tk) * DM + 16 * lane); H1 = *(const v4u*)(H2 + (size_t)(tk) * DM + 16 * lane + 8); } while (0)
            P7_TLOAD(ch0, ch1, tok0);
#pragma unroll 1
            for (int s = 0; s < 4; ++s) {
                if (s < 3) P7_TLOAD(nh0, nh1, tok0 + s + 1);
                const int tokc = tok0 + s;
                const f32x4* spp = (const f32x4*)(SSP + (size_t)tokc * 16); const f32x4 q0 = spp[0], q1 = spp[1], q2 = spp[2], q3 = spp[3];
                const float* shp = mods + (size_t)mod_index(tokc) * MODW + 3 * DM + 16 * lane;
                const f32x4 sh0 = *(const f32x4*)(shp), sh1 = *(const f32x4*)(shp + 4), sh2v = *(const f32x4*)(shp + 8), sh3 = *(const f32x4*)(shp + 12);
                unsigned ctab_ = ctabp; asm volatile("" : "+v"(ctab_));
                topk_stage2(TL4 + s * 256, lane, ctab_, TE + s * 128, TG + s * 128);
                const v4u a = ch0, b = ch1;
                const float ssr = ((q0[0] + q0[1]) + (q0[2] + q0[3])) + ((q1[0] + q1[1]) + (q1[2] + q1[3])) + ((q2[0] + q2[1]) + (q2[2] + q2[3])) + ((q3[0] + q3[1]) + (q3[2] + q3[3]));
                const float rstd = 1.f / sqrtf(ssr * (1.f / DM) + EPS);
                float hv[16];
                hv[0] = bflo(a.x); hv[1] = bfhi(a.x); hv[2] = bflo(a.y); hv[3] = bfhi(a.y); hv[4] = bflo(a.z); hv[5] = bfhi(a.z); hv[6] = bflo(a.w); hv[7] = bfhi(a.w);
                hv[8] = bflo(b.x); hv[9] = bfhi(b.x); hv[10] = bflo(b.y); hv[11] = bfhi(b.y); hv[12] = bflo(b.z); hv[13] = bfhi(b.z); hv[14] = bflo(b.w); hv[15] = bfhi(b.w);
#pragma unroll
                for (int i = 0; i < 4; ++i) { hv[i] = hv[i] * rstd + sh0[i]; hv[4 + i] = hv[4 + i] * rstd + sh1[i]; hv[8 + i] = hv[8 + i] * rstd + sh2v[i]; hv[12 + i] = hv[12 + i] * rstd + sh3[i]; }
                float am = 0.f;
#pragma unroll
                for (int i = 0; i < 16; ++i) am = fmaxf(am, fabsf(hv[i]));
                am = wave_max(am);
                const float inv = am > 0.f ? 119.f / am : 0.f;
                if (lane == 0) HST[s] = am * (1.f / 119.f);
                v4u qv;
#pragma unroll
                for (int j = 0; j < 4; ++j) { unsigned w = 0;
#pragma unroll
                    for (int i = 0; i < 4; ++i) { int q = (int)rintf(hv[4 * j + i] * inv); w |= ((unsigned)q & 0xffu) << (8 * i); }
                    qv[j] = w; }
                *(v4u*)(H2Q + s * 1024 + 16 * lane) = qv;
                ch0 = nh0; ch1 = nh1;
            }
#undef P7_TLOAD
        }
        {
            unsigned* LEO = (unsigned*)(wl + P7_LE);
            int ee0[4], ee1[4]; float gg0[4], gg1[4], us0[4], us1[4], vs0[4], vs1[4];
#pragma unroll
            for (int s = 0; s < 4; ++s) { ee0[s] = TE[s * 128 + lane]; ee1[s] = TE[s * 128 + 64 + lane]; gg0[s] = TG[s * 128 + lane]; gg1[s] = TG[s * 128 + 64 + lane]; }
#pragma unroll
            for (int s = 0; s < 4; ++s) { us0[s] = SU[ee0[s]]; us1[s] = SU[ee1[s]]; vs0[s] = SV[ee0[s]]; vs1[s] = SV[ee1[s]]; }
#pragma unroll
            for (int s = 0; s < 4; ++s) { const int e0 = ee0[s], e1 = ee1[s]; const int c0 = e0 >> P7_CSH, c1 = e1 >> P7_CSH; int base = s * 128;
#pragma unroll
                for (int c = 0; c < P7_NCH; ++c) {
                    const unsigned long long m0 = __ballot(c0 == c), m1 = __ballot(c1 == c);
                    const int n0 = __popcll(m0), n = n0 + __popcll(m1);
                    if (c0 == c) { const int p = base + mbcnt64(m0); LEO[p] = (unsigned)e0 << 9; LG[p] = gg0[s] * vs0[s]; LSU[p] = us0[s]; }
                    if (c1 == c) { const int p = base + n0 + mbcnt64(m1); LEO[p] = (unsigned)e1 << 9; LG[p] = gg1[s] * vs1[s]; LSU[p] = us1[s]; }
                    base += n;
                } }
        }
        typedef __attribute__((address_space(1))) v4u GV4;
        if (!(dry && (MK_DRY_SKIP & 1))) {
            int lane_u = F.lane; asm volatile("" : "+v"(lane_u));
            const int su = lane_u >> 4, ju = lane_u & 15; const unsigned j16 = 16u * (unsigned)ju;
            const unsigned* LEOs = (const unsigned*)(wl + P7_LE) + su * 128; float* LGs = LG + su * 128; const float* LSUs = LSU + su * 128;
            const unsigned long long u8i = (unsigned long long)U8;
            unsigned hh[2][4], hl[2][4];
#pragma unroll
            for (int i = 0; i < 2; ++i) { const v4u ha = *(const v4u*)(H2Q + su * 1024 + 512 * i + 32 * ju), hb = *(const v4u*)(H2Q + su * 1024 + 512 * i + 32 * ju + 16);
#pragma unroll
                for (int w = 0; w < 4; ++w) { unsigned lo16[2], hi16[2];
#pragma unroll
                    for (int h = 0; h < 2; ++h) { const unsigned d = (w < 2 ? ha : hb)[2 * (w & 1) + h];
                        const unsigned t = ((d & 0x7f7f7f7fu) + 0x08080808u) ^ (d & 0x80808080u);
                        unsigned l = (t & 0x0f0f0f0fu) ^ 0x08080808u, g = (t >> 4) & 0x0f0f0f0fu;
                        l = (l | (l >> 4)) & 0x00ff00ffu; l = (l | (l >> 8)) & 0xffffu; g = (g | (g >> 4)) & 0x00ff00ffu; g = (g | (g >> 8)) & 0xffffu;
                        lo16[h] = l; hi16[h] = g; }
                    hl[i][w] = lo16[0] | (lo16[1] << 16); hh[i][w] = hi16[0] | (hi16[1] << 16); } }
            const float hs = HST[su];
            const bool b0 = (ju & 1) != 0, b1 = (ju & 2) != 0; const int rr = ju & 3;
            v4u A[4][2], B[4][2], C[4][2], D[4][2];
#define P7_ULOAD(R, t) do { const v4u eo_ = *(const v4u*)(LEOs + 4 * (t)); \
            _Pragma("unroll") for (int r = 0; r < 4; ++r) { unsigned o_ = eo_[r] + j16; asm volatile("" : "+v"(o_)); \
                R[r][0] = *(const GV4*)(u8i + o_); R[r][1] = *(const GV4*)(u8i + o_ + 256); } \
            __builtin_amdgcn_sched_barrier(0); } while (0)
#define P7_SCOMP_U(R, t) do { const float su_ = LSUs[4 * (t) + rr], g_ = LGs[4 * (t) + rr]; int p_[4]; \
                _Pragma("unroll") for (int r = 0; r < 4; ++r) { int ah = 0, al = 0; \
                    _Pragma("unroll") for (int i = 0; i < 2; ++i) { _Pragma("unroll") for (int w = 0; w < 4; ++w) { \
                        ah = __builtin_amdgcn_sdot8((int)hh[i][w], (int)R[r][i][w], ah, false); al = __builtin_amdgcn_sdot8((int)hl[i][w], (int)R[r][i][w], al, false); } } \
                    p_[r] = 16 * ah + al; } \
                const int q01 = (b0 ? p_[1] : p_[0]) + (int)dppu<0xB1>((unsigned)(b0 ? p_[0] : p_[1])); const int q23 = (b0 ? p_[3] : p_[2]) + (int)dppu<0xB1>((unsigned)(b0 ? p_[2] : p_[3])); \
                int q_ = (b1 ? q23 : q01) + (int)dppu<0x4E>((unsigned)(b1 ? q01 : q23)); q_ += (int)dppu<0x128>((unsigned)q_); q_ += (int)dppu<0x124>((unsigned)q_); \
                const float dotf = (float)q_ * (hs * su_); LGs[4 * (t) + rr] = g_ * gelu_fast(dotf); } while (0)
            P7_ULOAD(A, 0); P7_ULOAD(B, 1); P7_ULOAD(C, 2);
#pragma unroll 1
            for (int t = 0; t < 28; t += 4) {
                P7_ULOAD(D, t + 3); P7_SCOMP_U(A, t);
                P7_ULOAD(A, t + 4); P7_SCOMP_U(B, t + 1);
                P7_ULOAD(B, t + 5); P7_SCOMP_U(C, t + 2);
                P7_ULOAD(C, t + 6); P7_SCOMP_U(D, t + 3);
                asm volatile("" ::: "memory");
            }
            P7_ULOAD(D, 31); P7_SCOMP_U(A, 28); P7_SCOMP_U(B, 29); P7_SCOMP_U(C, 30); P7_SCOMP_U(D, 31);
#undef P7_SCOMP_U
#undef P7_ULOAD
        }
        float cscale; int sumq8;
        {
            int lane_q = F.lane; asm volatile("" : "+v"(lane_q));
            const int sq = lane_q >> 4, jq = lane_q & 15;
            const float* lg = LG + sq * 128 + 8 * jq; const f32x4 c0 = *(const f32x4*)lg, c1 = *(const f32x4*)(lg + 4);
            float m = fmaxf(fmaxf(fmaxf(fabsf(c0[0]), fabsf(c0[1])), fmaxf(fabsf(c0[2]), fabsf(c0[3]))), fmaxf(fmaxf(fabsf(c1[0]), fabsf(c1[1])), fmaxf(fabsf(c1[2]), fabsf(c1[3]))));
            m = rowmax16f(m);
            cscale = m * (1.f / 127.f); const float iv = m > 0.f ? 127.f / m : 0.f;
            v2u w; w.x = 0u; w.y = 0u;
#pragma unroll
            for (int k = 0; k < 4; ++k) { w.x |= ((unsigned)(int)rintf(c0[k] * iv) & 0xffu) << (8 * k); w.y |= ((unsigned)(int)rintf(c1[k] * iv) & 0xffu) << (8 * k); }
            *(v2u*)(wl + P7_LQ + (sq * 32 + 2 * jq) * 4) = w;
            int sq8 = 0;
#pragma unroll
            for (int k = 0; k < 4; ++k) sq8 += (int)rintf(c0[k] * iv) + (int)rintf(c1[k] * iv);
            sumq8 = 8 * rowsum16i(sq8);
        }
        int acc[64];
#pragma unroll
        for (int i = 0; i < 64; ++i) acc[i] = 0;
        if (!(dry && (MK_DRY_SKIP & 2))) {
            int lane_v = F.lane; asm volatile("" : "+v"(lane_v));
            const int sv_ = lane_v >> 4, jv = lane_v & 15; const unsigned j16 = 16u * (unsigned)jv;
            const unsigned* LEOs = (const unsigned*)(wl + P7_LE) + sv_ * 128; const int* LQs = (const int*)(wl + P7_LQ) + sv_ * 32;
            const unsigned long long v8i = (unsigned long long)V8;
            v4u A[4][2], B[4][2], C[4][2];
#define P7_VLOAD(R, t) do { const v4u eo_ = *(const v4u*)(LEOs + 4 * (t)); \
            _Pragma("unroll") for (int r = 0; r < 4; ++r) { unsigned o_ = eo_[r] + j16; asm volatile("" : "+v"(o_)); \
                R[r][0] = *(const GV4*)(v8i + o_); R[r][1] = *(const GV4*)(v8i + o_ + 256); } \
            __builtin_amdgcn_sched_barrier(0); } while (0)
#define P7_SCOMP_V(R, t) do { const int cq_ = LQs[(t)]; \
                _Pragma("unroll") for (int i = 0; i < 2; ++i) { _Pragma("unroll") for (int w = 0; w < 4; ++w) { \
                    const unsigned x_ = __builtin_amdgcn_perm(R[1][i][w], R[0][i][w], 0x05010400u), y_ = __builtin_amdgcn_perm(R[1][i][w], R[0][i][w], 0x07030602u); \
                    const unsigned c_ = __builtin_amdgcn_perm(R[3][i][w], R[2][i][w], 0x05010400u), e_ = __builtin_amdgcn_perm(R[3][i][w], R[2][i][w], 0x07030602u); \
                    unsigned tb_[4]; tb_[0] = __builtin_amdgcn_perm(c_, x_, 0x05040100u); tb_[1] = __builtin_amdgcn_perm(c_, x_, 0x07060302u); tb_[2] = __builtin_amdgcn_perm(e_, y_, 0x05040100u); tb_[3] = __builtin_amdgcn_perm(e_, y_, 0x07060302u); \
                    _Pragma("unroll") for (int b = 0; b < 4; ++b) {     \
                        acc[32 * i + 8 * w + 2 * b]     = __builtin_amdgcn_sdot4((int)(tb_[b] & 0x0f0f0f0fu), cq_, acc[32 * i + 8 * w + 2 * b], false); \
                        acc[32 * i + 8 * w + 2 * b + 1] = __builtin_amdgcn_sdot4((int)tb_[b], cq_, acc[32 * i + 8 * w + 2 * b + 1], false); } } } } while (0)
            P7_VLOAD(A, 0); P7_VLOAD(B, 1);
#pragma unroll 1
            for (int t = 0; t < 30; t += 3) {
                P7_VLOAD(C, t + 2); P7_SCOMP_V(A, t);
                P7_VLOAD(A, t + 3); P7_SCOMP_V(B, t + 1);
                P7_VLOAD(B, t + 4); P7_SCOMP_V(C, t + 2);
                asm volatile("" ::: "memory");
            }
            P7_SCOMP_V(A, 30); P7_SCOMP_V(B, 31);
#undef P7_SCOMP_V
#undef P7_VLOAD
        }
        {
            int lane_f = F.lane; asm volatile("" : "+v"(lane_f));
            const int sf = lane_f >> 4, jf = lane_f & 15; const int tok = tok0 + sf;
            const float* xrow = F.out + O_Y + (size_t)tok * DM + 32 * jf;
            const float* ga2 = mods + (size_t)mod_index(tok0) * MODW + 5 * DM + 32 * jf;
            const float* gf = F.in[I_GFINAL] + 32 * jf;
            float* yrow = dry ? (float*)(F.ws + WS_MIX) + (size_t)(tok & 8191) * DM + 32 * jf : F.out + O_Y + (size_t)tok * DM + 32 * jf;
            float xs[64]; float ss = 0.f;
#pragma unroll
            for (int i = 0; i < 2; ++i) {
#pragma unroll
                for (int hh_ = 0; hh_ < 2; ++hh_) { f32x4 xv[4], gv[4];
#pragma unroll
                    for (int q = 0; q < 4; ++q) { xv[q] = *(const f32x4*)(xrow + 512 * i + 16 * hh_ + 4 * q); gv[q] = *(const f32x4*)(ga2 + 512 * i + 16 * hh_ + 4 * q); }
#pragma unroll
                    for (int q = 0; q < 4; ++q)
#pragma unroll
                        for (int k = 0; k < 4; ++k) { const int ci = 32 * i + 16 * hh_ + 4 * q + k;
                            const float pv = (k & 1) ? (float)(acc[ci] - acc[ci - 1]) * (cscale * (1.f / 16.f)) : (float)(acc[ci] - sumq8) * cscale;
                            const float t = xv[q][k] + gv[q][k] * pv; xs[ci] = t; ss += t * t; }
                    asm volatile("" ::: "memory"); } }
            const float rstd = 1.f / sqrtf(rowsum16f(ss) * (1.f / DM) + EPS);
#pragma unroll
            for (int i = 0; i < 2; ++i) {
#pragma unroll
                for (int hh_ = 0; hh_ < 2; ++hh_) { f32x4 gfv[4];
#pragma unroll
                    for (int q = 0; q < 4; ++q) gfv[q] = *(const f32x4*)(gf + 512 * i + 16 * hh_ + 4 * q);
#pragma unroll
                    for (int q = 0; q < 4; ++q) { f32x4 o;
#pragma unroll
                        for (int k = 0; k < 4; ++k) o[k] = xs[32 * i + 16 * hh_ + 4 * q + k] * rstd * gfv[q][k];
                        *(f32x4*)(yrow + 512 * i + 16 * hh_ + 4 * q) = o; }
                    asm volatile("" ::: "memory"); } }
        }
    }
}

__global__ void __launch_bounds__(NWAVES * 64, 2) mk_fwd(Args args) {
    extern __shared__ __attribute__((aligned(16))) unsigned char lds[];
    Frame F;
    F.lds = lds;
    F.tid = threadIdx.x; F.lane = F.tid & 63; F.wave = __builtin_amdgcn_readfirstlane(F.tid >> 6);
    F.G = gridDim.x; { const int bx = blockIdx.x; F.vcu = (F.G % 8 == 0) ? (bx % 8) * (F.G / 8) + bx / 8 : bx; }
    F.in = args.in; F.out = args.out; F.ws = args.ws;
    LAS unsigned char* lds3 = (LAS unsigned char*)lds;
    volatile LAS unsigned* MISC = (volatile LAS unsigned*)(lds3 + MISC_OFF);
    for (int u = F.tid; u < (LDS_BYTES - LDSCTL_OFF) / 4; u += NWAVES * 64) ((LAS unsigned*)(lds3 + LDSCTL_OFF))[u] = 0u;
    __syncthreads();
    unsigned* ctl = (unsigned*)(args.ws + WS_CTL);
    XcdBarrier bar; bar.bar = ctl + CW_BAR; bar.x = 0; bar.st = nullptr;
    const bool one_launch = (args.ph_hi - args.ph_lo) > 1;
    if (one_launch) bar = xcd_barrier_post(ctl + CW_BAR, MISC + 8);
    const int lo = args.ph_lo, hi = args.ph_hi;
#ifndef MK_PHASE_MASK
#define MK_PHASE_MASK 0xff
#endif
#define IN(k) (((MK_PHASE_MASK >> (k)) & 1) && lo <= (k) && (k) < hi)
#define SEAM(k) do { if (IN(k) && IN((k) + 1)) xcd_barrier(bar); } while (0)

#define DUPQ(k) (MK_DUP == (k))
    if (IN(0)) { if (DUPQ(0)) { p0_phase(F); xcd_barrier(bar); } p0_phase(F); SEAM(0); }
    if (IN(1)) { if (DUPQ(1)) { norm_phase(F, 0); xcd_barrier(bar); } norm_phase(F, 0); bias_items(F); SEAM(1); }
    if (IN(2)) {
        pg8::Gemm g{(const pg8::bf16_t*)(F.ws + WS_H), (const pg8::bf16_t*)(F.ws + WS_WIN), NTOK, D_IN, DM}; pg8::StaticOrder S; S.init(NTOK, D_IN, F.G, (int)blockIdx.x);
        EpiInProj E{(bf16*)(F.ws + WS_Q), (bf16*)(F.ws + WS_K), (bf16*)(F.ws + WS_VT), (bf16*)(F.ws + WS_XR), (bf16*)(F.ws + WS_YG), F.out + O_NEWK, F.out + O_NEWV, (const f32x4*)(F.ws + WS_ROPE)};
        if (DUPQ(2)) { pg8::gemm_phase<EpiInProj, pg8::StaticOrder, true, true>(lds3, g, S, E); xcd_barrier(bar); }
        pg8::gemm_phase<EpiInProj, pg8::StaticOrder, true, true>(lds3, g, S, E);
        SEAM(2);
    }
    if (IN(3)) { if (DUPQ(3)) { p3_phase(F, MK_P3_TYPES); xcd_barrier(bar); } p3_phase(F); SEAM(3); }
    if (IN(4)) {
        pg8::Gemm g{(const pg8::bf16_t*)(F.ws + WS_MIX), (const pg8::bf16_t*)(F.ws + WS_WOUT), NTOK, DM, DM}; pg8::StaticOrder S; S.init(NTOK, DM, F.G, (int)blockIdx.x);
        EpiOutProj E{F.in[I_XP], F.in[I_XS], (const float*)(F.ws + WS_MODS), F.in[I_GFFN], F.out + O_Y, (bf16*)(F.ws + WS_H), (float*)(F.ws + WS_SSP)};
        if (DUPQ(4)) { pg8::gemm_phase<EpiOutProj, pg8::StaticOrder, true, true>(lds3, g, S, E); xcd_barrier(bar); }
        pg8::gemm_phase<EpiOutProj, pg8::StaticOrder, true, true>(lds3, g, S, E);
        SEAM(4);
    }
    if (IN(6)) {
        pg8::Gemm g{(const pg8::bf16_t*)(F.ws + WS_H), (const pg8::bf16_t*)(F.ws + WS_WC), NTOK, 2048, DM}; pg8::StaticOrder S; S.init(NTOK, 2048, F.G, (int)blockIdx.x);
        EpiScores E{(bf16*)(F.ws + WS_SC), (const float*)(F.ws + WS_SSP), (const float*)(F.ws + WS_BIAS)};
        if (DUPQ(6)) { pg8::gemm_phase<EpiScores, pg8::StaticOrder, true, true>(lds3, g, S, E); xcd_barrier(bar); }
        pg8::gemm_phase<EpiScores, pg8::StaticOrder, true, true>(lds3, g, S, E);
        SEAM(6);
    }
    if (IN(7)) { if (DUPQ(7)) { p7_phase(F, true); xcd_barrier(bar); } p7_phase(F, false); }
#undef IN
#undef SEAM
}

extern "C" void kernel_launch(void* const* d_in, const int* in_sizes, int n_in, void* d_out, int out_size, void* d_ws, size_t ws_size, hipStream_t stream) {
    static int grid = 0;
    if (grid == 0) {
        if (n_in != 26 || ws_size < WS_END) { fprintf(stderr, "kernel_launch: unexpected n_in %d / ws %zu\n", n_in, ws_size); grid = -1; return; }
        int dev = 0, cus = 0, per_cu = 0;
        if (hipGetDevice(&dev) != hipSuccess || hipDeviceGetAttribute(&cus, hipDeviceAttributeMultiprocessorCount, dev) != hipSuccess) { grid = -1; return; }
        if (hipFuncSetAttribute((const void*)mk_fwd, hipFuncAttributeMaxDynamicSharedMemorySize, LDS_BYTES) != hipSuccess) { fprintf(stderr, "kernel_launch: hipFuncSetAttribute failed\n"); grid = -1; return; }
        if (hipOccupancyMaxActiveBlocksPerMultiprocessor(&per_cu, (const void*)mk_fwd, NWAVES * 64, LDS_BYTES) != hipSuccess || per_cu < 1)
            fprintf(stderr, "kernel_launch: occupancy query reports %d blocks per CU\n", per_cu);
        (void)hipGetLastError();
        grid = cus;
        if (grid != 256) fprintf(stderr, "kernel_launch: note: %d CUs\n", grid);
    }
    if (grid < 0) return;
    (void)hipMemsetAsync((char*)d_ws + WS_CTL, 0, CTL_ZERO_BYTES, stream);
    Args a{};
    for (int i = 0; i < 26; ++i) a.in[i] = (const float*)d_in[i];
    a.out = (float*)d_out; a.ws = (unsigned char*)d_ws;
    if (MK_N_LAUNCHES == 1) {
        a.ph_lo = 0; a.ph_hi = N_PHASES; a.li = 0;
        hipLaunchKernelGGL(mk_fwd, dim3(grid), dim3(NWAVES * 64), LDS_BYTES, stream, a);
    } else {
        for (int li = 0; li < N_PHASES; ++li) { a.ph_lo = li; a.ph_hi = li + 1; a.li = li;
            hipLaunchKernelGGL(mk_fwd, dim3(grid), dim3(NWAVES * 64), LDS_BYTES, stream, a); }
    }
}
```

Before: 616.7 us.

## Move PEER U quantization into idle GEMM blocks and store residual in bf16

```diff
diff --git a/kernel.hip b/kernel.hip
--- a/kernel.hip
+++ b/kernel.hip
@@ -45,7 +45,8 @@
 
 template <class Epi, class Sched, bool ALIGN_EPI = false, bool SP2 = false>
 __device__ __forceinline__ void gemm_phase(PG8_LAS unsigned char* lds, const Gemm g, const Sched& S, const Epi& E) {
-    const int tid = threadIdx.x, wid = __builtin_amdgcn_readfirstlane(tid >> 6), lane = tid & 63, wr = wid >> 2, wc = wid & 3, fr = lane & 15, fq = lane >> 4;
+    int tid_ = threadIdx.x; asm volatile("" : "+v"(tid_));
+    const int tid = tid_, wid = __builtin_amdgcn_readfirstlane(tid >> 6), lane = tid & 63, wr = wid >> 2, wc = wid & 3, fr = lane & 15, fq = lane >> 4;
     const int K = g.K, nt = K / BK;
     unsigned voffA[2], voffB[2];
 #pragma unroll
@@ -133,7 +134,10 @@
             }
         }
         if constexpr (ALIGN_EPI) { if (wr == 0) PG8_BAR; }
-        E(acc, cur, wr, wc, fr, fq); S.done(cur);
+        { int te_ = threadIdx.x; asm volatile("" : "+v"(te_));
+          const int we_ = __builtin_amdgcn_readfirstlane(te_ >> 6), le_ = te_ & 63;
+          E(acc, cur, we_ >> 2, we_ & 3, le_ & 15, le_ >> 4); }
+        S.done(cur);
         if (!has_next) break;
 #pragma unroll
         for (int a = 0; a < 2; ++a)
@@ -194,6 +198,7 @@
 constexpr size_t WS_XR   = 168 * MiB;
 constexpr size_t WS_YG   = 184 * MiB;
 constexpr size_t WS_HF   = 200 * MiB;
+constexpr size_t WS_X1   = 208 * MiB;
 constexpr size_t WS_SC   = 144 * MiB;
 constexpr size_t WS_END  = 232 * MiB;
 constexpr int VT_LAT_OFF = NSEQ_C * 2 * 64 * SEQ_C;
@@ -320,6 +325,8 @@
 __device__ __forceinline__ int mod_index(int tok) { return tok < NCTX ? 0 : 1 + ((tok - NCTX) >> 10); }
 __device__ __forceinline__ const float* x_row(const Frame& F, int tok) { return tok < NCTX ? F.in[I_XP] + (size_t)tok * DM : F.in[I_XS] + (size_t)(tok - NCTX) * DM; }
 
+__device__ __forceinline__ int hw_lane() { int l; asm volatile("v_mbcnt_lo_u32_b32 %0, -1, 0\n\tv_mbcnt_hi_u32_b32 %0, -1, %0" : "=v"(l)); return l; }
+#define REFRESH_IDS(F) do { F.lane = hw_lane(); F.tid = F.wave * 64 + F.lane; } while (0)
 template <class RowMap>
 __device__ __forceinline__ void p0_transpose_item(const float* W, int K, int N, bf16* WT, float* scr, int item, int lane, RowMap rowmap, float scale = 1.f) {
     const int nblk = N / 32, kb = item / nblk, nb = item % nblk, k0 = 64 * kb, n0 = 32 * nb;
@@ -335,6 +342,50 @@
 }
 struct MapId { __device__ __forceinline__ int operator()(int n) const { return n; } };
 struct MapWin { __device__ __forceinline__ int operator()(int n) const { if (n >= 640) return n; const int hb = n & ~63, o = n & 63; return hb + ((o & 31) << 1) + (o >> 5); } };
+
+__device__ __forceinline__ bool u_in_p2(int G) { return 2 * G - (NTOK / 256) * (D_IN / 256) == 64 && G == 256; }
+__device__ __forceinline__ void quant_rows(Frame& F, int it_lo, int it_hi, int w, int nw) {
+    const int lane = F.lane;
+    for (int it0 = it_lo + 4 * w; it0 < it_hi; it0 += 4 * nw) {
+        f32x4 a[4][4];
+#pragma unroll
+        for (int r = 0; r < 4; ++r) { const int it = it0 + r, tb = it >> 14, row = it & 16383;
+            const float* src = (tb ? F.in[I_PV] : F.in[I_PU]) + (size_t)row * DM + 16 * lane;
+#pragma unroll
+            for (int j = 0; j < 4; ++j) a[r][j] = *(const f32x4*)(src + 4 * j); }
+        float am[4];
+#pragma unroll
+        for (int r = 0; r < 4; ++r) { float m = 0.f;
+#pragma unroll
+            for (int j = 0; j < 4; ++j) m = fmaxf(m, fmaxf(fmaxf(fabsf(a[r][j][0]), fabsf(a[r][j][1])), fmaxf(fabsf(a[r][j][2]), fabsf(a[r][j][3]))));
+            am[r] = m; }
+#pragma unroll
+        for (int r = 0; r < 4; ++r) am[r] = wave_max(am[r]);
+#pragma unroll
+        for (int r = 0; r < 4; ++r) { const int it = it0 + r, tb = it >> 14, row = it & 16383;
+            if (tb) {
+                const float inv = am[r] > 0.f ? 7.f / am[r] : 0.f;
+                v2u o2;
+#pragma unroll
+                for (int h = 0; h < 2; ++h) { unsigned w = 0;
+#pragma unroll
+                    for (int c = 0; c < 8; ++c) { int q = (int)rintf(a[r][2 * h + (c >> 2)][c & 3] * inv); q = q > 7 ? 7 : (q < -7 ? -7 : q); w |= ((unsigned)((c & 1) ? q : q + 8) & 0xfu) << (4 * c); }
+                    o2[h] = w; }
+                *(v2u*)(F.ws + WS_V + (size_t)row * (DM / 2) + 8 * lane) = o2;
+                if (lane == 0) ((float*)(F.ws + WS_SV))[row] = am[r] * (1.f / 7.f);
+            } else {
+                const float inv = am[r] > 0.f ? 7.f / am[r] : 0.f;
+                v2u o2;
+#pragma unroll
+                for (int h = 0; h < 2; ++h) { unsigned w = 0;
+#pragma unroll
+                    for (int c = 0; c < 8; ++c) { int q = (int)rintf(a[r][2 * h + (c >> 2)][c & 3] * inv); q = q > 7 ? 7 : (q < -7 ? -7 : q); w |= ((unsigned)q & 0xfu) << (4 * c); }
+                    o2[h] = w; }
+                *(v2u*)(F.ws + WS_U + (size_t)row * (DM / 2) + 8 * lane) = o2;
+                if (lane == 0) ((float*)(F.ws + WS_SU))[row] = am[r] * (1.f / 7.f);
+            } }
+    }
+}
 
 __device__ __forceinline__ void p0_phase(Frame& F) {
     float* ldsf = (float*)F.lds;
@@ -415,45 +466,7 @@
               p0_transpose_item(src, 64, 64, dst, scr, sub, lane, MapId(), -LOG2E); }
         }
     }
-    for (int it0 = 4 * gw; it0 < 2 * 16384; it0 += 4 * NGW) {
-        f32x4 a[4][4];
-#pragma unroll
-        for (int r = 0; r < 4; ++r) { const int it = it0 + r, tb = it >> 14, row = it & 16383;
-            const float* src = (tb ? F.in[I_PV] : F.in[I_PU]) + (size_t)row * DM + 16 * lane;
-#pragma unroll
-            for (int j = 0; j < 4; ++j) a[r][j] = *(const f32x4*)(src + 4 * j); }
-        float am[4];
-#pragma unroll
-        for (int r = 0; r < 4; ++r) { float m = 0.f;
-#pragma unroll
-            for (int j = 0; j < 4; ++j) m = fmaxf(m, fmaxf(fmaxf(fabsf(a[r][j][0]), fabsf(a[r][j][1])), fmaxf(fabsf(a[r][j][2]), fabsf(a[r][j][3]))));
-            am[r] = m; }
-#pragma unroll
-        for (int r = 0; r < 4; ++r) am[r] = wave_max(am[r]);
-#pragma unroll
-        for (int r = 0; r < 4; ++r) { const int it = it0 + r, tb = it >> 14, row = it & 16383;
-            if (tb) {
-                const float inv = am[r] > 0.f ? 7.f / am[r] : 0.f;
-                v2u o2;
-#pragma unroll
-                for (int h = 0; h < 2; ++h) { unsigned w = 0;
-#pragma unroll
-                    for (int c = 0; c < 8; ++c) { int q = (int)rintf(a[r][2 * h + (c >> 2)][c & 3] * inv); q = q > 7 ? 7 : (q < -7 ? -7 : q); w |= ((unsigned)((c & 1) ? q : q + 8) & 0xfu) << (4 * c); }
-                    o2[h] = w; }
-                *(v2u*)(F.ws + WS_V + (size_t)row * (DM / 2) + 8 * lane) = o2;
-                if (lane == 0) ((float*)(F.ws + WS_SV))[row] = am[r] * (1.f / 7.f);
-            } else {
-                const float inv = am[r] > 0.f ? 7.f / am[r] : 0.f;
-                v2u o2;
-#pragma unroll
-                for (int h = 0; h < 2; ++h) { unsigned w = 0;
-#pragma unroll
-                    for (int c = 0; c < 8; ++c) { int q = (int)rintf(a[r][2 * h + (c >> 2)][c & 3] * inv); q = q > 7 ? 7 : (q < -7 ? -7 : q); w |= ((unsigned)q & 0xfu) << (4 * c); }
-                    o2[h] = w; }
-                *(v2u*)(F.ws + WS_U + (size_t)row * (DM / 2) + 8 * lane) = o2;
-                if (lane == 0) ((float*)(F.ws + WS_SU))[row] = am[r] * (1.f / 7.f);
-            } }
-    }
+    quant_rows(F, u_in_p2(F.G) ? 16384 : 0, 2 * 16384, gw, NGW);
     const int gt = v * 512 + tid, NGT = F.G * 512;
     for (int e = gt; e < 8 * 256 * 128; e += NGT) {
         const int c = e & 127, bp = e >> 7, kvh = c >> 6, p = c & 63, old = (p & 1) ? 32 + (p >> 1) : (p >> 1);
@@ -556,7 +569,7 @@
 };
 struct EpiOutProj {
     static constexpr bool PERM = true;
-    const float *xp, *xs, *mods, *gffn; float* x1; bf16* ap; float* ssp;
+    const float *xp, *xs, *mods, *gffn; bf16* x1; bf16* ap; float* ssp;
     __device__ __forceinline__ void operator()(const f32x4 (&acc)[2][2][4][2], const pg8::Unit& u, int wr, int wc, int fr, int fq) const {
         const int mi = u.pm < 32 ? 0 : 1 + ((u.pm - 32) >> 2);
         const float* mv = mods + (size_t)mi * MODW;
@@ -584,7 +597,7 @@
                     const int m = 2 * (h4 & 1) + mm;
                     const size_t off = (size_t)(row0 + ai * 128 + m * 16) * DM + c;
                     const f32x4 o0 = xv[mm][0] + gv0 * acc[ai][bj][m][0], o1 = xv[mm][1] + gv1 * acc[ai][bj][m][1];
-                    *(f32x4*)(x1 + off) = o0; *(f32x4*)(x1 + off + 4) = o1;
+                    { v4u xw; xw.x = pk2(o0[0], o0[1]); xw.y = pk2(o0[2], o0[3]); xw.z = pk2(o1[0], o1[1]); xw.w = pk2(o1[2], o1[3]); *(v4u*)(x1 + off) = xw; }
                     ssq[ai][m] += ((o0[0] * o0[0] + o0[1] * o0[1]) + (o0[2] * o0[2] + o0[3] * o0[3])) + ((o1[0] * o1[0] + o1[1] * o1[1]) + (o1[2] * o1[2] + o1[3] * o1[3]));
                     const f32x4 t0 = o0 * g20, t1 = o1 * g21; v4u w; w.x = pk2(t0[0], t0[1]); w.y = pk2(t0[2], t0[3]); w.z = pk2(t1[0], t1[1]); w.w = pk2(t1[2], t1[3]);
                     *(v4u*)(ap + off) = w;
@@ -991,7 +1004,7 @@
 __device__ __forceinline__ float rflf(float v) { return __builtin_bit_cast(float, __builtin_amdgcn_readfirstlane(__builtin_bit_cast(int, v))); }
 
 __device__ __forceinline__ void p7_phase(Frame& F, bool dry) {
-    const int lane0 = F.lane, wave = F.wave;
+    const int lane0 = hw_lane(), wave = F.wave;
     if (dry && (MK_DRY_SKIP & 16) && wave >= 4) return;
     unsigned char* wl = F.lds + wave * P7_WL;
     int* TE = (int*)(wl + P7_TE); float* TG = (float*)(wl + P7_TG);
@@ -1010,7 +1023,7 @@
 #pragma unroll 1
     for (int tg = 0; tg < ntg; ++tg) {
         const int tok0 = (F.vcu * ntg + tg) * (NWAVES * 4) + wave * 4;
-        int lane = F.lane; asm volatile("" : "+v"(lane));
+        int lane = hw_lane(); asm volatile("" : "+v"(lane));
         {
             unsigned* TL4 = (unsigned*)(wl + P7_LE);
             topk_stage1(SC, tok0, lane, TL4);
@@ -1071,7 +1084,7 @@
         }
         typedef __attribute__((address_space(1))) v4u GV4;
         if (!(dry && (MK_DRY_SKIP & 1))) {
-            int lane_u = F.lane; asm volatile("" : "+v"(lane_u));
+            int lane_u = hw_lane(); asm volatile("" : "+v"(lane_u));
             const int su = lane_u >> 4, ju = lane_u & 15; const unsigned j16 = 16u * (unsigned)ju;
             const unsigned* LEOs = (const unsigned*)(wl + P7_LE) + su * 128; float* LGs = LG + su * 128; const float* LSUs = LSU + su * 128;
             const unsigned long long u8i = (unsigned long long)U8;
@@ -1117,7 +1130,7 @@
         }
         float cscale; int sumq8;
         {
-            int lane_q = F.lane; asm volatile("" : "+v"(lane_q));
+            int lane_q = hw_lane(); asm volatile("" : "+v"(lane_q));
             const int sq = lane_q >> 4, jq = lane_q & 15;
             const float* lg = LG + sq * 128 + 8 * jq; const f32x4 c0 = *(const f32x4*)lg, c1 = *(const f32x4*)(lg + 4);
             float m = fmaxf(fmaxf(fmaxf(fabsf(c0[0]), fabsf(c0[1])), fmaxf(fabsf(c0[2]), fabsf(c0[3]))), fmaxf(fmaxf(fabsf(c1[0]), fabsf(c1[1])), fmaxf(fabsf(c1[2]), fabsf(c1[3]))));
@@ -1136,7 +1149,7 @@
 #pragma unroll
         for (int i = 0; i < 64; ++i) acc[i] = 0;
         if (!(dry && (MK_DRY_SKIP & 2))) {
-            int lane_v = F.lane; asm volatile("" : "+v"(lane_v));
+            int lane_v = hw_lane(); asm volatile("" : "+v"(lane_v));
             const int sv_ = lane_v >> 4, jv = lane_v & 15; const unsigned j16 = 16u * (unsigned)jv;
             const unsigned* LEOs = (const unsigned*)(wl + P7_LE) + sv_ * 128; const int* LQs = (const int*)(wl + P7_LQ) + sv_ * 32;
             const unsigned long long v8i = (unsigned long long)V8;
@@ -1166,9 +1179,9 @@
 #undef P7_VLOAD
         }
         {
-            int lane_f = F.lane; asm volatile("" : "+v"(lane_f));
+            int lane_f = hw_lane(); asm volatile("" : "+v"(lane_f));
             const int sf = lane_f >> 4, jf = lane_f & 15; const int tok = tok0 + sf;
-            const float* xrow = F.out + O_Y + (size_t)tok * DM + 32 * jf;
+            const bf16* xrow = (const bf16*)(F.ws + WS_X1) + (size_t)tok * DM + 32 * jf;
             const float* ga2 = mods + (size_t)mod_index(tok0) * MODW + 5 * DM + 32 * jf;
             const float* gf = F.in[I_GFINAL] + 32 * jf;
             float* yrow = dry ? (float*)(F.ws + WS_MIX) + (size_t)(tok & 8191) * DM + 32 * jf : F.out + O_Y + (size_t)tok * DM + 32 * jf;
@@ -1176,15 +1189,19 @@
 #pragma unroll
             for (int i = 0; i < 2; ++i) {
 #pragma unroll
-                for (int hh_ = 0; hh_ < 2; ++hh_) { f32x4 xv[4], gv[4];
-#pragma unroll
-                    for (int q = 0; q < 4; ++q) { xv[q] = *(const f32x4*)(xrow + 512 * i + 16 * hh_ + 4 * q); gv[q] = *(const f32x4*)(ga2 + 512 * i + 16 * hh_ + 4 * q); }
+                for (int hh_ = 0; hh_ < 2; ++hh_) { f32x4 gv[4];
+                    const v4u xa = *(const v4u*)(xrow + 512 * i + 16 * hh_), xb = *(const v4u*)(xrow + 512 * i + 16 * hh_ + 8);
+#pragma unroll
+                    for (int q = 0; q < 4; ++q) gv[q] = *(const f32x4*)(ga2 + 512 * i + 16 * hh_ + 4 * q);
+                    float xv[16];
+                    xv[0] = bflo(xa.x); xv[1] = bfhi(xa.x); xv[2] = bflo(xa.y); xv[3] = bfhi(xa.y); xv[4] = bflo(xa.z); xv[5] = bfhi(xa.z); xv[6] = bflo(xa.w); xv[7] = bfhi(xa.w);
+                    xv[8] = bflo(xb.x); xv[9] = bfhi(xb.x); xv[10] = bflo(xb.y); xv[11] = bfhi(xb.y); xv[12] = bflo(xb.z); xv[13] = bfhi(xb.z); xv[14] = bflo(xb.w); xv[15] = bfhi(xb.w);
 #pragma unroll
                     for (int q = 0; q < 4; ++q)
 #pragma unroll
                         for (int k = 0; k < 4; ++k) { const int ci = 32 * i + 16 * hh_ + 4 * q + k;
                             const float pv = (k & 1) ? (float)(acc[ci] - acc[ci - 1]) * (cscale * (1.f / 16.f)) : (float)(acc[ci] - sumq8) * cscale;
-                            const float t = xv[q][k] + gv[q][k] * pv; xs[ci] = t; ss += t * t; }
+                            const float t = xv[4 * q + k] + gv[q][k] * pv; xs[ci] = t; ss += t * t; }
                     asm volatile("" ::: "memory"); } }
             const float rstd = 1.f / sqrtf(rowsum16f(ss) * (1.f / DM) + EPS);
 #pragma unroll
@@ -1227,30 +1244,31 @@
 
 #define DUPQ(k) (MK_DUP == (k))
     if (IN(0)) { if (DUPQ(0)) { p0_phase(F); xcd_barrier(bar); } p0_phase(F); SEAM(0); }
-    if (IN(1)) { if (DUPQ(1)) { norm_phase(F, 0); xcd_barrier(bar); } norm_phase(F, 0); bias_items(F); SEAM(1); }
-    if (IN(2)) {
+    if (IN(1)) { REFRESH_IDS(F); if (DUPQ(1)) { norm_phase(F, 0); xcd_barrier(bar); } norm_phase(F, 0); bias_items(F); SEAM(1); }
+    if (IN(2)) { REFRESH_IDS(F);
         pg8::Gemm g{(const pg8::bf16_t*)(F.ws + WS_H), (const pg8::bf16_t*)(F.ws + WS_WIN), NTOK, D_IN, DM}; pg8::StaticOrder S; S.init(NTOK, D_IN, F.G, (int)blockIdx.x);
         EpiInProj E{(bf16*)(F.ws + WS_Q), (bf16*)(F.ws + WS_K), (bf16*)(F.ws + WS_VT), (bf16*)(F.ws + WS_XR), (bf16*)(F.ws + WS_YG), F.out + O_NEWK, F.out + O_NEWV, (const f32x4*)(F.ws + WS_ROPE)};
         if (DUPQ(2)) { pg8::gemm_phase<EpiInProj, pg8::StaticOrder, true, true>(lds3, g, S, E); xcd_barrier(bar); }
         pg8::gemm_phase<EpiInProj, pg8::StaticOrder, true, true>(lds3, g, S, E);
+        if (u_in_p2(F.G) && (int)blockIdx.x >= 192) quant_rows(F, 0, 16384, ((int)blockIdx.x - 192) * NWAVES + F.wave, 64 * NWAVES);
         SEAM(2);
     }
-    if (IN(3)) { if (DUPQ(3)) { p3_phase(F, MK_P3_TYPES); xcd_barrier(bar); } p3_phase(F); SEAM(3); }
-    if (IN(4)) {
+    if (IN(3)) { REFRESH_IDS(F); if (DUPQ(3)) { p3_phase(F, MK_P3_TYPES); xcd_barrier(bar); } p3_phase(F); SEAM(3); }
+    if (IN(4)) { REFRESH_IDS(F);
         pg8::Gemm g{(const pg8::bf16_t*)(F.ws + WS_MIX), (const pg8::bf16_t*)(F.ws + WS_WOUT), NTOK, DM, DM}; pg8::StaticOrder S; S.init(NTOK, DM, F.G, (int)blockIdx.x);
-        EpiOutProj E{F.in[I_XP], F.in[I_XS], (const float*)(F.ws + WS_MODS), F.in[I_GFFN], F.out + O_Y, (bf16*)(F.ws + WS_H), (float*)(F.ws + WS_SSP)};
+        EpiOutProj E{F.in[I_XP], F.in[I_XS], (const float*)(F.ws + WS_MODS), F.in[I_GFFN], (bf16*)(F.ws + WS_X1), (bf16*)(F.ws + WS_H), (float*)(F.ws + WS_SSP)};
         if (DUPQ(4)) { pg8::gemm_phase<EpiOutProj, pg8::StaticOrder, true, true>(lds3, g, S, E); xcd_barrier(bar); }
         pg8::gemm_phase<EpiOutProj, pg8::StaticOrder, true, true>(lds3, g, S, E);
         SEAM(4);
     }
-    if (IN(6)) {
+    if (IN(6)) { REFRESH_IDS(F);
         pg8::Gemm g{(const pg8::bf16_t*)(F.ws + WS_H), (const pg8::bf16_t*)(F.ws + WS_WC), NTOK, 2048, DM}; pg8::StaticOrder S; S.init(NTOK, 2048, F.G, (int)blockIdx.x);
         EpiScores E{(bf16*)(F.ws + WS_SC), (const float*)(F.ws + WS_SSP), (const float*)(F.ws + WS_BIAS)};
         if (DUPQ(6)) { pg8::gemm_phase<EpiScores, pg8::StaticOrder, true, true>(lds3, g, S, E); xcd_barrier(bar); }
         pg8::gemm_phase<EpiScores, pg8::StaticOrder, true, true>(lds3, g, S, E);
         SEAM(6);
     }
-    if (IN(7)) { if (DUPQ(7)) { p7_phase(F, true); xcd_barrier(bar); } p7_phase(F, false); }
+    if (IN(7)) { REFRESH_IDS(F); if (DUPQ(7)) { p7_phase(F, true); xcd_barrier(bar); } p7_phase(F, false); }
 #undef IN
 #undef SEAM
 }
```

After: 589.0 us. 4.5% less time.
